# Kernel tuning notes

Hardware: AMD Instinct MI355X
Metric: run time of the kernel (lower is better)

Reference implementation:

```python
"""One inference step of a 4-layer YOCO-style hybrid decoder trunk (prompt group + sample group, same weights).

Layer pattern (DEPTH=4): [A, A, B, B]. Every layer is a macaron block:
  x += 0.5 * SwiGLU1(rmsnorm(x));  x += mixer(rmsnorm(x));  x += 0.5 * SwiGLU2(rmsnorm(x))
Mixer A: short gated convolution  y = W_out( B * conv3( C * U ) ),  [B|C|U] = h @ W_in (one combined projection).
Mixer B: sliding-window (128) grouped-query attention with learned per-head sinks, partial rotary
  (first quarter of head dims, theta 5e5) and QK RMS-norm. The K/V of both B layers is ONE shared
  K/V computed once from the residual stream after the last A layer (incl. its channel mixers).

Inputs:
  x_prompt   (BATCH, SEQ, D_MODEL)            positions 0..SEQ-1
  x_sample   (DEC_BATCH, DEC_SEQ, D_MODEL)    positions PAST_LEN..PAST_LEN+DEC_SEQ-1
  state_conv (N_A, DEC_BATCH, CONV_W-1, D_MODEL)  last 2 conv-input rows (C*U) per A layer
  cache_k    (DEC_BATCH, W_BUF, N_KV_HEADS, HEAD_DIM)  shared window K (normed, rotated), positions PAST_LEN-W_BUF..PAST_LEN-1
  cache_v    (DEC_BATCH, W_BUF, N_KV_HEADS, HEAD_DIM)  shared window V
  + weights.
Output tuple:
  (y_prompt (BATCH, SEQ, D_MODEL),
   y_sample (DEC_BATCH, DEC_SEQ, D_MODEL),
   new_state_conv_prompt (N_A, BATCH, CONV_W-1, D_MODEL),
   new_cache_k_prompt (BATCH, W_BUF, N_KV_HEADS, HEAD_DIM),
   new_cache_v_prompt (BATCH, W_BUF, N_KV_HEADS, HEAD_DIM),
   new_state_conv_sample (N_A, DEC_BATCH, CONV_W-1, D_MODEL),
   new_cache_k_sample (DEC_BATCH, W_BUF, N_KV_HEADS, HEAD_DIM),
   new_cache_v_sample (DEC_BATCH, W_BUF, N_KV_HEADS, HEAD_DIM))
"""
import math
import jax, jax.numpy as jnp
from jax import lax

D_MODEL = 1024
BATCH = 2
SEQ = 8192
DEPTH = 4
DEC_BATCH = 128
DEC_SEQ = 1
PAST_LEN = 8192

N_A = DEPTH // 2
N_B = DEPTH - N_A
CONV_W = 3
N_HEADS = 16
N_KV_HEADS = 4
HEAD_DIM = D_MODEL // N_HEADS
GROUP = N_HEADS // N_KV_HEADS
ROT_DIM = HEAD_DIM // 4
ROPE_THETA = 500000.0
WINDOW = 128
BLOCK = 128
D_FF = 2816
EPS = 1e-6
W_BUF = min(WINDOW, PAST_LEN)


def _rmsnorm(x, g):
    xf = x.astype(jnp.float32)
    y = xf * lax.rsqrt(jnp.mean(xf * xf, axis=-1, keepdims=True) + EPS)
    return (y * g.astype(jnp.float32)).astype(x.dtype)


def _swiglu(h, w_gate, w_up, w_down):
    return (jax.nn.silu(h @ w_gate) * (h @ w_up)) @ w_down


def _rope(x, pos):
    half = ROT_DIM // 2
    inv_freq = ROPE_THETA ** (-jnp.arange(0, ROT_DIM, 2, dtype=jnp.float32) / ROT_DIM)
    ang = pos.astype(jnp.float32)[:, None] * inv_freq[None, :]
    cos = jnp.cos(ang)[:, None, :]
    sin = jnp.sin(ang)[:, None, :]
    xr = x[..., :ROT_DIM].astype(jnp.float32)
    x1, x2 = xr[..., :half], xr[..., half:]
    rot = jnp.concatenate([x1 * cos - x2 * sin, x2 * cos + x1 * sin], axis=-1)
    return jnp.concatenate([rot.astype(x.dtype), x[..., ROT_DIM:]], axis=-1)


def _short_conv_mixer(h, conv_state, w_in, w_conv, w_out):
    S = h.shape[1]
    b, c, u = jnp.split(h @ w_in, 3, axis=-1)
    cu = c * u
    ext = jnp.concatenate([conv_state.astype(cu.dtype), cu], axis=1)
    conv = sum(w_conv[j] * ext[:, j:j + S] for j in range(CONV_W))
    y = (b * conv) @ w_out
    return y, ext[:, -(CONV_W - 1):]


def _shared_kv(x, pos, g_kv, w_kv, g_knorm):
    B, S, _ = x.shape
    kv = _rmsnorm(x, g_kv) @ w_kv
    k, v = jnp.split(kv, 2, axis=-1)
    k = k.reshape(B, S, N_KV_HEADS, HEAD_DIM)
    v = v.reshape(B, S, N_KV_HEADS, HEAD_DIM)
    k = _rope(_rmsnorm(k, g_knorm), pos)
    return k, v


def _queries(h, pos, w_q, g_qnorm):
    B, S, _ = h.shape
    q = (h @ w_q).reshape(B, S, N_HEADS, HEAD_DIM)
    return _rope(_rmsnorm(q, g_qnorm), pos)


def _sink_weights(s, valid, sinks):
    sk = sinks.astype(jnp.float32).reshape(N_KV_HEADS, GROUP)[:, :, None, None]
    s = jnp.where(valid, s, -jnp.inf)
    m = jnp.maximum(jnp.max(s, axis=-1, keepdims=True), sk)
    p = jnp.exp(s - m)
    return p / (jnp.sum(p, axis=-1, keepdims=True) + jnp.exp(sk - m))


def _banded_window_attention(q, k, v, sinks):
    B, S, _, _ = q.shape
    nblk = S // BLOCK
    qb = q.reshape(B, nblk, BLOCK, N_KV_HEADS, GROUP, HEAD_DIM)
    kb = k.reshape(B, nblk, BLOCK, N_KV_HEADS, HEAD_DIM)
    vb = v.reshape(B, nblk, BLOCK, N_KV_HEADS, HEAD_DIM)
    kk = jnp.concatenate([jnp.concatenate([jnp.zeros_like(kb[:, :1]), kb[:, :-1]], axis=1), kb], axis=2)
    vv = jnp.concatenate([jnp.concatenate([jnp.zeros_like(vb[:, :1]), vb[:, :-1]], axis=1), vb], axis=2)
    s = jnp.einsum('bnqhgd,bnshd->bnhgqs', qb, kk).astype(jnp.float32) * (1.0 / math.sqrt(HEAD_DIM))
    qi = jnp.arange(BLOCK)[:, None] + BLOCK
    kj = jnp.arange(2 * BLOCK)[None, :]
    rel = qi - kj
    band = (rel >= 0) & (rel < WINDOW)
    kpos = (jnp.arange(nblk)[:, None, None] - 1) * BLOCK + kj[None]
    valid = (band[None] & (kpos >= 0))[None, :, None, None]
    w = _sink_weights(s, valid, sinks)
    o = jnp.einsum('bnhgqs,bnshd->bnqhgd', w.astype(v.dtype), vv)
    return o.reshape(B, S, N_HEADS * HEAD_DIM)


def _cached_window_attention(q, k_new, v_new, cache_k, cache_v, sinks):
    Bd, Sd, _, _ = q.shape
    kk = jnp.concatenate([cache_k.astype(k_new.dtype), k_new], axis=1)
    vv = jnp.concatenate([cache_v.astype(v_new.dtype), v_new], axis=1)
    qg = q.reshape(Bd, Sd, N_KV_HEADS, GROUP, HEAD_DIM)
    s = jnp.einsum('bqhgd,bshd->bhgqs', qg, kk).astype(jnp.float32) * (1.0 / math.sqrt(HEAD_DIM))
    qpos = PAST_LEN + jnp.arange(Sd)
    kpos = jnp.concatenate([PAST_LEN - W_BUF + jnp.arange(W_BUF), PAST_LEN + jnp.arange(Sd)])
    rel = qpos[:, None] - kpos[None, :]
    valid = ((rel >= 0) & (rel < WINDOW))[None, None, None]
    w = _sink_weights(s, valid, sinks)
    o = jnp.einsum('bhgqs,bshd->bqhgd', w.astype(vv.dtype), vv)
    return o.reshape(Bd, Sd, N_HEADS * HEAD_DIM)


def _trunk(x, pos, conv_in, cache_k, cache_v,
           g_ffn1, w_ffn1_gate, w_ffn1_up, w_ffn1_down, g_mix,
           g_ffn2, w_ffn2_gate, w_ffn2_up, w_ffn2_down,
           w_in_a, conv_w, w_out_a, g_kv, w_kv, g_knorm,
           w_q, g_qnorm, sinks, w_o):
    new_conv = []
    k = v = None
    for i in range(DEPTH):
        if i == N_A:
            k, v = _shared_kv(x, pos, g_kv, w_kv, g_knorm)
        x = x + 0.5 * _swiglu(_rmsnorm(x, g_ffn1[i]), w_ffn1_gate[i], w_ffn1_up[i], w_ffn1_down[i])
        h = _rmsnorm(x, g_mix[i])
        if i < N_A:
            y, st = _short_conv_mixer(h, conv_in[i], w_in_a[i], conv_w[i], w_out_a[i])
            new_conv.append(st)
        else:
            j = i - N_A
            q = _queries(h, pos, w_q[j], g_qnorm[j])
            if cache_k is None:
                o = _banded_window_attention(q, k, v, sinks[j])
            else:
                o = _cached_window_attention(q, k, v, cache_k, cache_v, sinks[j])
            y = o @ w_o[j]
        x = x + y
        x = x + 0.5 * _swiglu(_rmsnorm(x, g_ffn2[i]), w_ffn2_gate[i], w_ffn2_up[i], w_ffn2_down[i])
    if cache_k is None:
        kb, vb = k[:, -W_BUF:], v[:, -W_BUF:]
    else:
        kb = jnp.concatenate([cache_k.astype(k.dtype), k], axis=1)[:, -W_BUF:]
        vb = jnp.concatenate([cache_v.astype(v.dtype), v], axis=1)[:, -W_BUF:]
    return x, jnp.stack(new_conv), kb, vb


def setup_inputs(seed: int = 0) -> dict:
    key = jax.random.key(seed)
    ks = jax.random.split(key, 24)

    def nrm(k, shape, scale):
        return jax.random.normal(k, shape, jnp.float32) * scale

    HKV = N_KV_HEADS * HEAD_DIM
    HQ = N_HEADS * HEAD_DIM
    return {
        "x_prompt": nrm(ks[0], (BATCH, SEQ, D_MODEL), 1.0),
        "x_sample": nrm(ks[1], (DEC_BATCH, DEC_SEQ, D_MODEL), 1.0),
        "state_conv": nrm(ks[2], (N_A, DEC_BATCH, CONV_W - 1, D_MODEL), 1.0),
        "cache_k": nrm(ks[3], (DEC_BATCH, W_BUF, N_KV_HEADS, HEAD_DIM), 1.0),
        "cache_v": nrm(ks[4], (DEC_BATCH, W_BUF, N_KV_HEADS, HEAD_DIM), 1.0),
        "g_ffn1": 1.0 + nrm(ks[5], (DEPTH, D_MODEL), 0.02),
        "w_ffn1_gate": nrm(ks[6], (DEPTH, D_MODEL, D_FF), D_MODEL ** -0.5),
        "w_ffn1_up": nrm(ks[7], (DEPTH, D_MODEL, D_FF), D_MODEL ** -0.5),
        "w_ffn1_down": nrm(ks[8], (DEPTH, D_FF, D_MODEL), D_FF ** -0.5),
        "g_mix": 1.0 + nrm(ks[9], (DEPTH, D_MODEL), 0.02),
        "g_ffn2": 1.0 + nrm(ks[10], (DEPTH, D_MODEL), 0.02),
        "w_ffn2_gate": nrm(ks[11], (DEPTH, D_MODEL, D_FF), D_MODEL ** -0.5),
        "w_ffn2_up": nrm(ks[12], (DEPTH, D_MODEL, D_FF), D_MODEL ** -0.5),
        "w_ffn2_down": nrm(ks[13], (DEPTH, D_FF, D_MODEL), D_FF ** -0.5),
        "w_in_a": nrm(ks[14], (N_A, D_MODEL, 3 * D_MODEL), D_MODEL ** -0.5),
        "conv_w": nrm(ks[15], (N_A, CONV_W, D_MODEL), CONV_W ** -0.5),
        "w_out_a": nrm(ks[16], (N_A, D_MODEL, D_MODEL), D_MODEL ** -0.5),
        "g_kv": 1.0 + nrm(ks[17], (D_MODEL,), 0.02),
        "w_kv": nrm(ks[18], (D_MODEL, 2 * HKV), D_MODEL ** -0.5),
        "g_knorm": 1.0 + nrm(ks[19], (HEAD_DIM,), 0.02),
        "w_q": nrm(ks[20], (N_B, D_MODEL, HQ), D_MODEL ** -0.5),
        "g_qnorm": 1.0 + nrm(ks[21], (N_B, HEAD_DIM), 0.02),
        "sinks": nrm(ks[22], (N_B, N_HEADS), 1.0),
        "w_o": nrm(ks[23], (N_B, HQ, D_MODEL), HQ ** -0.5),
    }


def reference(x_prompt, x_sample, state_conv, cache_k, cache_v,
              g_ffn1, w_ffn1_gate, w_ffn1_up, w_ffn1_down, g_mix,
              g_ffn2, w_ffn2_gate, w_ffn2_up, w_ffn2_down,
              w_in_a, conv_w, w_out_a, g_kv, w_kv, g_knorm,
              w_q, g_qnorm, sinks, w_o):
    weights = (g_ffn1, w_ffn1_gate, w_ffn1_up, w_ffn1_down, g_mix,
               g_ffn2, w_ffn2_gate, w_ffn2_up, w_ffn2_down,
               w_in_a, conv_w, w_out_a, g_kv, w_kv, g_knorm,
               w_q, g_qnorm, sinks, w_o)
    pos_p = jnp.arange(SEQ, dtype=jnp.int32)
    conv0 = jnp.zeros((N_A, x_prompt.shape[0], CONV_W - 1, D_MODEL), x_prompt.dtype)
    y_prompt, conv_p, k_p, v_p = _trunk(x_prompt, pos_p, conv0, None, None, *weights)
    pos_s = PAST_LEN + jnp.arange(x_sample.shape[1], dtype=jnp.int32)
    y_sample, conv_s, k_s, v_s = _trunk(x_sample, pos_s, state_conv, cache_k, cache_v, *weights)
    return (y_prompt, y_sample, conv_p, k_p, v_p, conv_s, k_s, v_s)
```

## Files before the change

### kernel.hip

```cpp
#include <hip/hip_runtime.h>
#include <hip/hip_cooperative_groups.h>
#include <cstdio>
#include <cstdint>
namespace cg = cooperative_groups;
#define N_LAUNCH_PER_PHASE 0
namespace pg8 {
#define PG8_LAS __attribute__((address_space(3)))
typedef unsigned short bf16_t;
typedef short bf16x8 __attribute__((ext_vector_type(8)));
typedef float f32x4 __attribute__((ext_vector_type(4)));
typedef unsigned u32x4 __attribute__((ext_vector_type(4)));
constexpr int BM = 256, BK = 64, HALF = 128, HTB = HALF * BK * 2  , STAGE_BYTES = 8 * HTB, NXCD = 8, WGM = 8;

__host__ __device__ __forceinline__ int lds_byte(int r, int c) { const int st = (r >> 4) * 2 + (c >> 5), rr = r & 15, cc = c & 31, ob = rr * 64 + cc * 2; return st * 1024 + (ob ^ (((ob >> 9) & 1) << 5)); }
__host__ __device__ __forceinline__ void stage_rc(int b, int& R, int& C) { const int st = b / 1024, sb = b % 1024, swz = sb ^ (((sb >> 9) & 1) << 5); R = (st >> 1) * 16 + swz / 64; C = (st & 1) * 32 + (swz % 64) / 2; }
__host__ __device__ __forceinline__ int perm32(int rho) { const int n = rho >> 4, i = rho & 15; return 8 * (i >> 2) + 4 * n + (i & 3); }

struct Unit { int pm, pn; };
struct Gemm { const bf16_t* A; const bf16_t* Bt; int M, N, K; };

struct StaticOrder {
    int nM, nN, nwg, G, c;
    __host__ __device__ void init(int M, int N, int G_, int c_) { nM = M / BM; nN = N / BM; nwg = nM * nN; G = G_; c = c_; }
    __host__ __device__ bool next(int i, Unit& u) const {
        const long L = (long)i * G + c; if (L >= nwg) return false;
        int wgid = (int)L; { const int q = nwg / NXCD, r = nwg % NXCD, xcd = wgid % NXCD, off = wgid / NXCD; wgid = (xcd < r ? xcd * (q + 1) : r * (q + 1) + (xcd - r) * q) + off; }
        const int nig = WGM * nN, gid = wgid / nig, fm = gid * WGM, gsz = (nM - fm) < WGM ? (nM - fm) : WGM;
        u.pm = fm + ((wgid % nig) % gsz); u.pn = (wgid % nig) / gsz; return true;
    }
    __device__ __forceinline__ void a_ready(const Unit&) const {}
    __device__ __forceinline__ void done(const Unit&) const {}
};

__device__ __forceinline__ unsigned cvt_pk_bf16(float lo, float hi) { unsigned r; asm volatile("v_cvt_pk_bf16_f32 %0, %1, %2" : "=v"(r) : "v"(lo), "v"(hi)); return r; }
#define PG8_EPI_CALL __device__ __forceinline__ void operator()(const f32x4 (&acc)[2][2][4][2], const Unit& u, int wr, int wc, int fr, int fq) const { \
        const int row0 = u.pm * BM + wr * 64 + fr; \
        _Pragma("unroll") for (int ai = 0; ai < 2; ++ai) _Pragma("unroll") for (int m = 0; m < 4; ++m) { \
            const f32x4 v[2][2] = {{acc[ai][0][m][0], acc[ai][0][m][1]}, {acc[ai][1][m][0], acc[ai][1][m][1]}}; \
            row(row0 + ai * HALF + m * 16, v, u.pn, wc, fr, fq); } }
typedef unsigned u32x2 __attribute__((ext_vector_type(2)));
constexpr int ROWS_REAL = 16512, ROWS_PROMPT = 16384, DM = 1024, DFF = 2816;
__device__ __forceinline__ float row_rstd(const float* ssq, int row) { return __builtin_amdgcn_rsqf(ssq[row] * (1.0f / 1024.0f) + 1e-6f); }
__device__ __forceinline__ float silu_mul(float g, float u) { return g * __builtin_amdgcn_rcpf(1.0f + __expf(-g)) * u; }

struct EpiSwiGLU {
    static constexpr bool PERM = true, AFTER_DRAIN = false;
    bf16_t* H; const float* ssq;
    __device__ __forceinline__ void row(const int row, const f32x4 (&v)[2][2], int pn, int wc, int fr, int fq) const {
        const float r = row_rstd(ssq, row);
        const f32x4 g0 = v[0][0] * r, g1 = v[0][1] * r, u0 = v[1][0] * r, u1 = v[1][1] * r;
        u32x4 w;
        w.x = cvt_pk_bf16(silu_mul(g0[0], u0[0]), silu_mul(g0[1], u0[1])); w.y = cvt_pk_bf16(silu_mul(g0[2], u0[2]), silu_mul(g0[3], u0[3]));
        w.z = cvt_pk_bf16(silu_mul(g1[0], u1[0]), silu_mul(g1[1], u1[1])); w.w = cvt_pk_bf16(silu_mul(g1[2], u1[2]), silu_mul(g1[3], u1[3]));
        *(u32x4*)(H + (size_t)row * DFF + pn * 128 + wc * 32 + 8 * fq) = w;
    }
    PG8_EPI_CALL
};

struct EpiResid {
    static constexpr bool PERM = false, AFTER_DRAIN = false;
    float* X; bf16_t* XB; float* ssq_next; float scale;
    __device__ __forceinline__ void row(const int row, const f32x4 (&v)[2][2], int pn, int wc, int fr, int fq) const {
        const int col0 = pn * BM + wc * 32 + 4 * fq; float ss = 0.f;
#pragma unroll
        for (int bj = 0; bj < 2; ++bj)
#pragma unroll
            for (int n = 0; n < 2; ++n) {
                const size_t off = (size_t)row * DM + col0 + bj * HALF + n * 16;
                f32x4 x = *(const f32x4*)(X + off); x = x + v[bj][n] * scale; *(f32x4*)(X + off) = x;
                u32x2 w; w.x = cvt_pk_bf16(x[0], x[1]); w.y = cvt_pk_bf16(x[2], x[3]); *(u32x2*)(XB + off) = w;
                ss += (x[0] * x[0] + x[1] * x[1]) + (x[2] * x[2] + x[3] * x[3]);
            }
        ss += __shfl_xor(ss, 16); ss += __shfl_xor(ss, 32);
        if (fq == 0) __hip_atomic_fetch_add(ssq_next + row, ss, __ATOMIC_RELAXED, __HIP_MEMORY_SCOPE_AGENT);
    }
    PG8_EPI_CALL
};

struct EpiInProj {
    static constexpr bool PERM = true, AFTER_DRAIN = false;
    bf16_t* CU; bf16_t* BZ; const float* ssq;
    __device__ __forceinline__ void row(const int row, const f32x4 (&v)[2][2], int pn, int wc, int fr, int fq) const {
        const float r = row_rstd(ssq, row);
        if (pn < 8) {
            const float r2 = r * r; const f32x4 p0 = v[0][0] * v[1][0] * r2, p1 = v[0][1] * v[1][1] * r2;
            u32x4 w; w.x = cvt_pk_bf16(p0[0], p0[1]); w.y = cvt_pk_bf16(p0[2], p0[3]); w.z = cvt_pk_bf16(p1[0], p1[1]); w.w = cvt_pk_bf16(p1[2], p1[3]);
            *(u32x4*)(CU + (size_t)row * DM + pn * 128 + wc * 32 + 8 * fq) = w;
        } else {
#pragma unroll
            for (int bj = 0; bj < 2; ++bj) {
                const f32x4 p0 = v[bj][0] * r, p1 = v[bj][1] * r;
                u32x4 w; w.x = cvt_pk_bf16(p0[0], p0[1]); w.y = cvt_pk_bf16(p0[2], p0[3]); w.z = cvt_pk_bf16(p1[0], p1[1]); w.w = cvt_pk_bf16(p1[2], p1[3]);
                *(u32x4*)(BZ + (size_t)row * DM + (pn - 8) * BM + bj * HALF + wc * 32 + 8 * fq) = w;
            }
        }
    }
    PG8_EPI_CALL
};

__device__ __forceinline__ void head_norm_rope(f32x4 (&v)[2][2], const f32x4 (&g)[2][2], int pos, int fq) {
    float ss = 0.f;
#pragma unroll
    for (int bj = 0; bj < 2; ++bj)
#pragma unroll
        for (int n = 0; n < 2; ++n) ss += (v[bj][n][0] * v[bj][n][0] + v[bj][n][1] * v[bj][n][1]) + (v[bj][n][2] * v[bj][n][2] + v[bj][n][3] * v[bj][n][3]);
    ss += __shfl_xor(ss, 16); ss += __shfl_xor(ss, 32);
    const float hr = __builtin_amdgcn_rsqf(ss * (1.0f / 64.0f) + 1e-6f);
#pragma unroll
    for (int bj = 0; bj < 2; ++bj)
#pragma unroll
        for (int n = 0; n < 2; ++n) v[bj][n] = v[bj][n] * hr * g[bj][n];
    const f32x4 x = v[0][0]; f32x4 o;
    const bool lo = (fq & 1) == 0;
    const float f0 = lo ? 1.0f : 0.001414213562373095f, f1 = lo ? 0.19392274474868576f : 0.0002742481756762073f;
    const float f2 = lo ? 0.03760603093086393f : 5.318295896944988e-05f, f3 = lo ? 0.007292664737217109f : 1.031338537721246e-05f;
    const float fr4[4] = {f0, f1, f2, f3};
#pragma unroll
    for (int e = 0; e < 4; ++e) {
        const float partner = __shfl_xor(x[e], 32);
        const float ang = (float)pos * fr4[e];
        double rev = (double)ang * 0.15915494309189535; rev -= __builtin_floor(rev);
        const float rv = (float)rev; const float s = __builtin_amdgcn_sinf(rv), c = __builtin_amdgcn_cosf(rv);
        o[e] = (fq < 2) ? (x[e] * c - partner * s) : (x[e] * c + partner * s);
    }
    v[0][0] = o;
}
__device__ __forceinline__ int row_pos(int row) { return row < ROWS_PROMPT ? (row & 8191) : 8192; }

struct EpiQ {
    static constexpr bool PERM = false, AFTER_DRAIN = false;
    bf16_t* Qb; const float* ssq; const float* gq;
    __device__ __forceinline__ void row(const int row, const f32x4 (&vin)[2][2], int pn, int wc, int fr, int fq) const {
        const int colh = pn * BM + 64 * wc + 4 * fq; const float r = row_rstd(ssq, row);
        f32x4 g[2][2], v[2][2];
#pragma unroll
        for (int bj = 0; bj < 2; ++bj)
#pragma unroll
            for (int n = 0; n < 2; ++n) { g[bj][n] = *(const f32x4*)(gq + 32 * bj + 16 * n + 4 * fq); v[bj][n] = vin[bj][n] * r; }
        head_norm_rope(v, g, row_pos(row), fq);
#pragma unroll
        for (int bj = 0; bj < 2; ++bj)
#pragma unroll
            for (int n = 0; n < 2; ++n) { const f32x4 x = v[bj][n] * 0.125f; u32x2 w; w.x = cvt_pk_bf16(x[0], x[1]); w.y = cvt_pk_bf16(x[2], x[3]);
                *(u32x2*)(Qb + (size_t)row * DM + colh + 32 * bj + 16 * n) = w; }
    }
    PG8_EPI_CALL
};

struct EpiKV {
    static constexpr bool PERM = false, AFTER_DRAIN = false;
    bf16_t* Kb; bf16_t* Vt; const float* ssq; const float* gk; float* ckp; float* cvp; float* cks; float* cvs;
    __device__ __forceinline__ void row(const int row, const f32x4 (&vin)[2][2], int pn, int wc, int fr, int fq) const {
        const int colh = 64 * wc + 4 * fq; const bool isk = (pn == 0); const float r = row_rstd(ssq, row);
        f32x4 g[2][2], v[2][2];
#pragma unroll
        for (int bj = 0; bj < 2; ++bj)
#pragma unroll
            for (int n = 0; n < 2; ++n) { g[bj][n] = *(const f32x4*)(gk + 32 * bj + 16 * n + 4 * fq); v[bj][n] = vin[bj][n] * r; }
        if (isk) head_norm_rope(v, g, row_pos(row), fq);
        float* cache = nullptr;
        if (row >= ROWS_PROMPT) cache = (isk ? cks : cvs) + ((size_t)(row - ROWS_PROMPT) * 128 + 127) * 256;
        else { const int t = row & 8191, b = row >> 13; if (t >= 8192 - 128) cache = (isk ? ckp : cvp) + ((size_t)b * 128 + (t - (8192 - 128))) * 256; }
#pragma unroll
        for (int bj = 0; bj < 2; ++bj)
#pragma unroll
            for (int n = 0; n < 2; ++n) {
                const f32x4 x = v[bj][n]; const int c = colh + 32 * bj + 16 * n;
                if (cache) *(f32x4*)(cache + c) = x;
                if (row < ROWS_PROMPT) {
                    if (isk) { u32x2 w; w.x = cvt_pk_bf16(x[0], x[1]); w.y = cvt_pk_bf16(x[2], x[3]); *(u32x2*)(Kb + (size_t)row * 256 + c) = w; }
                    else { const int t = row & 8191, b = row >> 13; const int d = 4 * fq + 32 * bj + 16 * n;
                        bf16_t* vp = Vt + ((size_t)(b * 4 + wc) * 64 + d) * 8192 + t;
                        const unsigned w0 = cvt_pk_bf16(x[0], x[1]), w1 = cvt_pk_bf16(x[2], x[3]);
                        vp[0] = (bf16_t)(w0 & 0xffffu); vp[8192] = (bf16_t)(w0 >> 16); vp[2 * 8192] = (bf16_t)(w1 & 0xffffu); vp[3 * 8192] = (bf16_t)(w1 >> 16); }
                }
            }
    }
    PG8_EPI_CALL
};
template <class Epi, class Sched, bool ALIGN_EPI = false, bool SP2 = false>
__device__ __forceinline__ void gemm_phase(const int tid, PG8_LAS unsigned char* lds, const Gemm g, const Sched& S, const Epi& E) {
    const int wid = __builtin_amdgcn_readfirstlane(tid >> 6), lane = tid & 63, wr = wid >> 2, wc = wid & 3, fr = lane & 15, fq = lane >> 4;
    const int K = g.K, nt = K / BK;
    unsigned voffA[2], voffB[2];
#pragma unroll
    for (int i = 0; i < 2; ++i) { int R, C; stage_rc(tid * 16 + i * 8192, R, C); const int Rb = Epi::PERM ? ((R & ~31) + perm32(R & 31)) : R;
        voffA[i] = (unsigned)(R * K + C) * 2u; voffB[i] = (unsigned)(Rb * K + C) * 2u; }
    const size_t kstep = (size_t)(BK * 2);
    const size_t hstep = (size_t)HALF * K * 2;
    const size_t tstep = 2 * hstep;
    const unsigned ldsw = (unsigned)wid * 1024u;
    const int aoff = lds_byte(wr * 64 + fr, fq * 8), boff = lds_byte(wc * 32 + fr, fq * 8);
#define PG8_SA(b, h) (((b) * 2 + (h)) * HTB)
#define PG8_SB(b, h) ((4 + (b) * 2 + (h)) * HTB)
#define PG8_STAGE(bufoff, gbase, voff) do { _Pragma("unroll") for (int _i = 0; _i < 2; ++_i) \
        __builtin_amdgcn_global_load_lds((const unsigned*)((const char*)(gbase) + (voff)[_i]), (PG8_LAS unsigned*)(lds + (bufoff) + ldsw + _i * 8192), 16, 0, 0); } while (0)
#define PG8_LDA(dst, b, h) do { _Pragma("unroll") for (int m = 0; m < 4; ++m) _Pragma("unroll") for (int k = 0; k < 2; ++k) dst[m][k] = *(const PG8_LAS bf16x8*)(lds + PG8_SA(b, h) + aoff + m * 2048 + k * 1024); } while (0)
#define PG8_LDB(dst, b, h) do { _Pragma("unroll") for (int n = 0; n < 2; ++n) _Pragma("unroll") for (int k = 0; k < 2; ++k) dst[n][k] = *(const PG8_LAS bf16x8*)(lds + PG8_SB(b, h) + boff + n * 2048 + k * 1024); } while (0)
#define PG8_MMA(ai, bj, At, Bt) do { __builtin_amdgcn_s_setprio(1); _Pragma("unroll") for (int m = 0; m < 4; ++m) _Pragma("unroll") for (int n = 0; n < 2; ++n) _Pragma("unroll") for (int k = 0; k < 2; ++k) \
        acc[ai][bj][m][n] = __builtin_amdgcn_mfma_f32_16x16x32_bf16(Bt[n][k], At[m][k], acc[ai][bj][m][n], 0, 0, 0); __builtin_amdgcn_s_setprio(0); } while (0)
#define PG8_WAIT_V(n) asm volatile("s_waitcnt vmcnt(" #n ")" ::: "memory")
#define PG8_WAIT_L(n) asm volatile("s_waitcnt lgkmcnt(" #n ")" ::: "memory")
#define PG8_BAR __builtin_amdgcn_s_barrier()
#define PG8_SCHED __builtin_amdgcn_sched_barrier(0)
    Unit cur, nxt; int ui = 0;
    if (!S.next(0, cur)) return;
    f32x4 acc[2][2][4][2];
#pragma unroll
    for (int a = 0; a < 2; ++a)
#pragma unroll
        for (int b = 0; b < 2; ++b)
#pragma unroll
            for (int m = 0; m < 4; ++m)
#pragma unroll
                for (int n = 0; n < 2; ++n) acc[a][b][m][n] = (f32x4){0.f, 0.f, 0.f, 0.f};
    bf16x8 At[4][2], B0[2][2], B1[2][2];
    const char* cA = (const char*)g.A + (size_t)cur.pm * tstep; const char* cB = (const char*)g.Bt + (size_t)cur.pn * tstep;
    S.a_ready(cur);
    if constexpr (SP2) {
        PG8_STAGE(PG8_SB(0, 0), cB, voffB); PG8_STAGE(PG8_SB(0, 1), cB + hstep, voffB); PG8_STAGE(PG8_SA(0, 0), cA, voffA); PG8_STAGE(PG8_SA(0, 1), cA + hstep, voffA);
        if (wr == 1) PG8_BAR;
        PG8_WAIT_V(2); PG8_BAR;
        PG8_STAGE(PG8_SB(1, 0), cB + kstep, voffB); PG8_STAGE(PG8_SA(1, 0), cA + kstep, voffA); PG8_STAGE(PG8_SB(1, 1), cB + hstep + kstep, voffB);
        PG8_WAIT_V(6); PG8_BAR;
    } else {
        PG8_STAGE(PG8_SB(0, 0), cB, voffB); PG8_STAGE(PG8_SA(0, 0), cA, voffA); PG8_STAGE(PG8_SB(0, 1), cB + hstep, voffB); PG8_STAGE(PG8_SA(0, 1), cA + hstep, voffA);
        if (wr == 1) PG8_BAR;
        PG8_WAIT_V(4); PG8_BAR;
        PG8_STAGE(PG8_SB(1, 0), cB + kstep, voffB); PG8_STAGE(PG8_SA(1, 0), cA + kstep, voffA); PG8_STAGE(PG8_SB(1, 1), cB + hstep + kstep, voffB);
        PG8_WAIT_V(6); PG8_BAR;
    }
    for (;;) {
        const bool has_next = S.next(ui + 1, nxt);
        const char* nA = has_next ? (const char*)g.A + (size_t)nxt.pm * tstep : cA; const char* nB = has_next ? (const char*)g.Bt + (size_t)nxt.pn * tstep : cB;
        for (int t = 0; t < nt; t += 2) {
            const bool last = (t == nt - 2);
            const char* a1 = cA + (size_t)(t + 1) * kstep;
            const char* a2 = last ? nA : cA + (size_t)(t + 2) * kstep; const char* b2 = last ? nB : cB + (size_t)(t + 2) * kstep;
            const char* a3 = a2 + kstep; const char* b3 = b2 + kstep;
            if (last && has_next) S.a_ready(nxt);
            if constexpr (SP2) {
            PG8_LDB(B0, 0, 0); PG8_LDB(B1, 0, 1); PG8_SCHED; PG8_LDA(At, 0, 0); PG8_STAGE(PG8_SA(1, 1), a1 + hstep, voffA);
            PG8_WAIT_V(8); PG8_WAIT_L(0); PG8_BAR; PG8_MMA(0, 0, At, B0); PG8_MMA(0, 1, At, B1); PG8_BAR; PG8_SCHED;
            PG8_LDA(At, 0, 1); PG8_STAGE(PG8_SB(0, 0), b2, voffB); PG8_STAGE(PG8_SB(0, 1), b2 + hstep, voffB); PG8_STAGE(PG8_SA(0, 0), a2, voffA);
            PG8_WAIT_V(8); PG8_WAIT_L(0); PG8_BAR; PG8_MMA(1, 0, At, B0); PG8_MMA(1, 1, At, B1); PG8_BAR; PG8_SCHED;
            PG8_LDB(B0, 1, 0); PG8_LDB(B1, 1, 1); PG8_SCHED; PG8_LDA(At, 1, 0); PG8_STAGE(PG8_SA(0, 1), a2 + hstep, voffA);
            PG8_WAIT_V(8); PG8_WAIT_L(0); PG8_BAR; PG8_MMA(0, 0, At, B0); PG8_MMA(0, 1, At, B1); PG8_BAR; PG8_SCHED;
            PG8_LDA(At, 1, 1); PG8_STAGE(PG8_SB(1, 0), b3, voffB); PG8_STAGE(PG8_SB(1, 1), b3 + hstep, voffB); PG8_STAGE(PG8_SA(1, 0), a3, voffA);
            PG8_WAIT_V(8); PG8_WAIT_L(0); PG8_BAR; PG8_MMA(1, 0, At, B0); PG8_MMA(1, 1, At, B1); PG8_BAR; PG8_SCHED;
            } else {
            PG8_LDB(B0, 0, 0); PG8_SCHED; PG8_LDA(At, 0, 0); PG8_STAGE(PG8_SA(1, 1), a1 + hstep, voffA);
            PG8_WAIT_L(8); PG8_BAR; PG8_WAIT_L(0); PG8_MMA(0, 0, At, B0); PG8_BAR; PG8_SCHED;
            PG8_LDB(B1, 0, 1); PG8_STAGE(PG8_SB(0, 0), b2, voffB);
            PG8_BAR; PG8_WAIT_L(0); PG8_MMA(0, 1, At, B1); PG8_BAR;
            PG8_LDA(At, 0, 1); PG8_STAGE(PG8_SA(0, 0), a2, voffA);
            PG8_BAR; PG8_WAIT_L(0); PG8_MMA(1, 0, At, B0); PG8_BAR; PG8_SCHED;
            PG8_STAGE(PG8_SB(0, 1), b2 + hstep, voffB);
            PG8_WAIT_V(6); PG8_BAR; PG8_MMA(1, 1, At, B1); PG8_BAR;
            PG8_LDB(B0, 1, 0); PG8_SCHED; PG8_LDA(At, 1, 0); PG8_STAGE(PG8_SA(0, 1), a2 + hstep, voffA);
            PG8_WAIT_L(8); PG8_BAR; PG8_WAIT_L(0); PG8_MMA(0, 0, At, B0); PG8_BAR; PG8_SCHED;
            PG8_LDB(B1, 1, 1); PG8_STAGE(PG8_SB(1, 0), b3, voffB);
            PG8_BAR; PG8_WAIT_L(0); PG8_MMA(0, 1, At, B1); PG8_BAR;
            PG8_LDA(At, 1, 1); PG8_STAGE(PG8_SA(1, 0), a3, voffA);
            PG8_BAR; PG8_WAIT_L(0); PG8_MMA(1, 0, At, B0); PG8_BAR; PG8_SCHED;
            PG8_STAGE(PG8_SB(1, 1), b3 + hstep, voffB);
            PG8_WAIT_V(6); PG8_BAR; PG8_MMA(1, 1, At, B1); PG8_BAR;
            }
        }
        if constexpr (ALIGN_EPI) { if (wr == 0) PG8_BAR; }
        if constexpr (!Epi::AFTER_DRAIN) { E(acc, cur, wr, wc, fr, fq); S.done(cur); }
        if (!has_next) break;
#pragma unroll
        for (int a = 0; a < 2; ++a)
#pragma unroll
            for (int b = 0; b < 2; ++b)
#pragma unroll
                for (int m = 0; m < 4; ++m)
#pragma unroll
                    for (int n = 0; n < 2; ++n) acc[a][b][m][n] = (f32x4){0.f, 0.f, 0.f, 0.f};
        cur = nxt; cA = nA; cB = nB; ++ui;
        if constexpr (ALIGN_EPI) { if (wr == 1) PG8_BAR; }
    }
    PG8_WAIT_V(0);
    if constexpr (!ALIGN_EPI) { if (wr == 0) PG8_BAR; }
    PG8_BAR;
    if constexpr (Epi::AFTER_DRAIN) { E.fused(acc, cur, wr, wc, fr, fq, lds, wid, lane); S.done(cur); }
#undef PG8_SA
#undef PG8_SB
#undef PG8_STAGE
#undef PG8_LDA
#undef PG8_LDB
#undef PG8_MMA
#undef PG8_WAIT_V
#undef PG8_WAIT_L
#undef PG8_BAR
#undef PG8_SCHED
}
}
#define LAS __attribute__((address_space(3)))
typedef unsigned short bf16;
typedef float f32x4 __attribute__((ext_vector_type(4)));
typedef unsigned u32x4 __attribute__((ext_vector_type(4)));
typedef unsigned u32x2 __attribute__((ext_vector_type(2)));
typedef short bf16x8 __attribute__((ext_vector_type(8)));
typedef short s16x4 __attribute__((ext_vector_type(4)));
#define LDS_WAIT() asm volatile("s_waitcnt lgkmcnt(0)" ::: "memory")

constexpr int D = 1024, FF = 2816, SEQ = 8192, MP = 16384, NSMP = 128, MR = 16512, MPAD = 16640;
constexpr int NWAVES = 8, NTHREADS = 512, LDS_BYTES = 147456;
#ifndef N_LAUNCH_PER_PHASE
#define N_LAUNCH_PER_PHASE 0
#endif
enum { I_XP = 0, I_XS, I_SCONV, I_CK, I_CV, I_GF1, I_W1G, I_W1U, I_W1D, I_GMIX, I_GF2, I_W2G, I_W2U, I_W2D, I_WINA, I_CONVW, I_WOUTA, I_GKV, I_WKV, I_GKN, I_WQ, I_GQN, I_SINKS, I_WO, N_IN };
constexpr size_t O_YP = 0, O_YS = 16777216, O_CONVP = 16908288, O_KP = 16916480, O_VP = 16982016, O_CONVS = 17047552, O_KS = 17571840, O_VS = 21766144, O_END = 25960448;
constexpr size_t MiB = 1u << 20;
constexpr size_t WS_SSQ = 0;
constexpr size_t SZ_WGU = (size_t)2 * FF * D * 2, SZ_WD = (size_t)D * FF * 2;
constexpr size_t WS_WGU = 1 * MiB;
constexpr size_t WS_WD = WS_WGU + 8 * SZ_WGU;
constexpr size_t WS_WIN = WS_WD + 8 * SZ_WD;
constexpr size_t WS_WOUT = WS_WIN + 2 * (size_t)3 * D * D * 2;
constexpr size_t WS_WKV = WS_WOUT + 2 * (size_t)D * D * 2;
constexpr size_t WS_WQ = WS_WKV + (size_t)512 * D * 2;
constexpr size_t WS_WO = WS_WQ + 2 * (size_t)D * D * 2;
constexpr size_t WS_XB = WS_WO + 2 * (size_t)D * D * 2;
constexpr size_t SZ_ACT = (size_t)MPAD * D * 2;
constexpr size_t WS_H = WS_XB + SZ_ACT;
constexpr size_t WS_KB = WS_H + (size_t)MPAD * FF * 2;
constexpr size_t WS_VT = WS_KB + (size_t)MP * 256 * 2;
constexpr size_t WS_END = WS_VT + (size_t)MP * 256 * 2;
static_assert(2 * SZ_ACT <= (size_t)MPAD * FF * 2, "overlays fit in H");

struct Args { const float* in[N_IN]; float* out; unsigned char* ws; int ph_lo, ph_hi; };
typedef const __attribute__((address_space(4))) Args* ArgsP;

__device__ __forceinline__ unsigned f2bf(float f) { unsigned u = __builtin_bit_cast(unsigned, f); return (u + 0x7fffu + ((u >> 16) & 1u)) >> 16; }
__device__ __forceinline__ unsigned pk2(float lo, float hi) { return f2bf(lo) | (f2bf(hi) << 16); }
__device__ __forceinline__ float bf2f(unsigned short b) { return __builtin_bit_cast(float, (unsigned)b << 16); }
__device__ __forceinline__ float bflo(unsigned w) { return __builtin_bit_cast(float, w << 16); }
__device__ __forceinline__ float bfhi(unsigned w) { return __builtin_bit_cast(float, w & 0xffff0000u); }
__device__ __forceinline__ float wave_sum(float v) {
#pragma unroll
    for (int o = 1; o < 64; o <<= 1) v += __shfl_xor(v, o);
    return v;
}
__device__ __forceinline__ float wave_max(float v) {
#pragma unroll
    for (int o = 1; o < 64; o <<= 1) v = fmaxf(v, __shfl_xor(v, o));
    return v;
}

__device__ __forceinline__ int rowmap(int mode, int n) {
    if (mode == 0) return n;
    if (mode == 1) return ((n >> 7) << 8) + (n & 127);
    if (mode == 2) return ((n >> 7) << 8) + 128 + (n & 127);
    if (mode == 3) {
        if (n < 1024) return 2048 + n;
        const int j = (n - 1024) & 1023; return ((j >> 7) << 8) + ((n >= 2048) ? 128 : 0) + (j & 127);
    }
    return (n & ~255) + (((n & 63) >> 5) << 7) + (((n >> 6) & 3) << 5) + (n & 31);
}
struct Job { const float* src; bf16* dst; const float* g; int K, N, mode; };
__device__ __forceinline__ Job get_job(ArgsP a, int j) {
    Job J; unsigned char* ws = a->ws;
    if (j < 24) {
        const int l = j / 6, r = j % 6, f = r / 3, t = r % 3;
        if (t < 2) { J.src = a->in[(f ? I_W2G : I_W1G) + t] + (size_t)l * D * FF; J.K = D; J.N = FF; J.dst = (bf16*)(ws + WS_WGU + (size_t)(2 * l + f) * SZ_WGU);
            J.g = a->in[f ? I_GF2 : I_GF1] + l * D; J.mode = 1 + t; }
        else { J.src = a->in[f ? I_W2D : I_W1D] + (size_t)l * FF * D; J.K = FF; J.N = D; J.dst = (bf16*)(ws + WS_WD + (size_t)(2 * l + f) * SZ_WD); J.g = nullptr; J.mode = 0; }
    } else if (j < 28) {
        const int i = (j - 24) >> 1, t = (j - 24) & 1;
        if (t == 0) { J.src = a->in[I_WINA] + (size_t)i * D * 3 * D; J.K = D; J.N = 3 * D; J.dst = (bf16*)(ws + WS_WIN + (size_t)i * 3 * D * D * 2); J.g = a->in[I_GMIX] + i * D; J.mode = 3; }
        else { J.src = a->in[I_WOUTA] + (size_t)i * D * D; J.K = D; J.N = D; J.dst = (bf16*)(ws + WS_WOUT + (size_t)i * D * D * 2); J.g = nullptr; J.mode = 0; }
    } else if (j == 28) {
        J.src = a->in[I_WKV]; J.K = D; J.N = 512; J.dst = (bf16*)(ws + WS_WKV); J.g = a->in[I_GKV]; J.mode = 4;
    } else {
        const int i = (j - 29) >> 1, t = (j - 29) & 1;
        if (t == 0) { J.src = a->in[I_WQ] + (size_t)i * D * D; J.K = D; J.N = D; J.dst = (bf16*)(ws + WS_WQ + (size_t)i * D * D * 2); J.g = a->in[I_GMIX] + (2 + i) * D; J.mode = 4; }
        else { J.src = a->in[I_WO] + (size_t)i * D * D; J.K = D; J.N = D; J.dst = (bf16*)(ws + WS_WO + (size_t)i * D * D * 2); J.g = nullptr; J.mode = 0; }
    }
    return J;
}
constexpr int NJOBS = 33;
__device__ __forceinline__ void transpose_item(const Job& J, int item, int lane) {
    const int nn = J.N >> 6, kb = item / nn, nb = item - kb * nn, k0 = kb * 32, n = nb * 64 + lane;
    const float* src = J.src + (size_t)k0 * J.N + n;
    float w[32];
#pragma unroll
    for (int j = 0; j < 32; ++j) w[j] = __builtin_nontemporal_load(src + (size_t)j * J.N);
    if (J.g) {
#pragma unroll
        for (int j = 0; j < 32; ++j) w[j] *= J.g[k0 + j];
    }
    bf16* dst = J.dst + (size_t)rowmap(J.mode, n) * J.K + k0;
#pragma unroll
    for (int c = 0; c < 4; ++c) { u32x4 o; o.x = pk2(w[8 * c], w[8 * c + 1]); o.y = pk2(w[8 * c + 2], w[8 * c + 3]); o.z = pk2(w[8 * c + 4], w[8 * c + 5]); o.w = pk2(w[8 * c + 6], w[8 * c + 7]);
        *(u32x4*)(dst + 8 * c) = o; }
}
__device__ __forceinline__ void prologue(ArgsP a, LAS unsigned char* lds, int gw, int ngw, int lane, int wave) {
    int base = 0;
    for (int j = 0; j < NJOBS; ++j) {
        const Job J = get_job(a, j); const int nitems = (J.K / 32) * (J.N / 64);
        int first = gw - (base % ngw); if (first < 0) first += ngw;
        for (int it = first; it < nitems; it += ngw) transpose_item(J, it, lane);
        base += nitems;
    }
    float* X = a->out; bf16* XB = (bf16*)(a->ws + WS_XB); float* ssq = (float*)(a->ws + WS_SSQ);
    for (int m = gw; m < MPAD; m += ngw) {
        u32x2* o8 = (u32x2*)(XB + (size_t)m * D) + lane;
        if (m < MR) {
            const float* src = (m < MP) ? a->in[I_XP] + (size_t)m * D : a->in[I_XS] + (size_t)(m - MP) * D;
            const f32x4* xr = (const f32x4*)src + lane; f32x4* xo = (f32x4*)(X + (size_t)m * D) + lane; float s = 0.f;
#pragma unroll
            for (int j = 0; j < 4; ++j) { const f32x4 v = xr[64 * j]; xo[64 * j] = v; s += (v[0] * v[0] + v[1] * v[1]) + (v[2] * v[2] + v[3] * v[3]);
                u32x2 w; w.x = pk2(v[0], v[1]); w.y = pk2(v[2], v[3]); o8[64 * j] = w; }
            s = wave_sum(s); if (lane == 0) ssq[m] = s;
        } else {
#pragma unroll
            for (int j = 0; j < 4; ++j) o8[64 * j] = (u32x2){0u, 0u};
            if (lane == 0) ssq[m] = 0.f;
        }
    }
    const int gt = gw * 64 + lane, ngt = ngw * 64;
    for (int i = gt; i < 12 * MPAD; i += ngt) ssq[MPAD + i] = 0.f;
    for (int i = gt; i < 2 * NSMP * 127 * 64; i += ngt) {
        const int which = i / (NSMP * 127 * 64), r = i % (NSMP * 127 * 64), b = r / (127 * 64), q = r % (127 * 64), jrow = q >> 6, c4 = q & 63;
        const f32x4 v = *((const f32x4*)(a->in[which ? I_CV : I_CK] + ((size_t)b * 128 + jrow + 1) * 256) + c4);
        *((f32x4*)(a->out + (which ? O_VS : O_KS) + ((size_t)b * 128 + jrow) * 256) + c4) = v;
    }
}

__device__ __forceinline__ void unpack8(const u32x4 w, float (&f)[8]) { f[0] = bflo(w.x); f[1] = bfhi(w.x); f[2] = bflo(w.y); f[3] = bfhi(w.y); f[4] = bflo(w.z); f[5] = bfhi(w.z); f[6] = bflo(w.w); f[7] = bfhi(w.w); }
__device__ __forceinline__ void conv_phase(ArgsP a, int layer, int gt, int ngt) {
    const bf16* CU = (const bf16*)(a->ws + WS_H); bf16* BZ = (bf16*)(a->ws + WS_H + SZ_ACT);
    const float* cw = a->in[I_CONVW] + (size_t)layer * 3 * D; const float* st = a->in[I_SCONV] + (size_t)layer * NSMP * 2 * D;
    float* convp = a->out + O_CONVP + (size_t)layer * 2 * 2 * D; float* convs = a->out + O_CONVS + (size_t)layer * NSMP * 2 * D;
    for (int idx = gt; idx < MR * 128; idx += ngt) {
        const int row = idx >> 7, c8 = (idx & 127) * 8;
        float b[8], c2[8], c1[8], c0[8];
        unpack8(*(const u32x4*)(BZ + (size_t)row * D + c8), b); unpack8(*(const u32x4*)(CU + (size_t)row * D + c8), c2);
        if (row < MP) {
            const int t = row & 8191;
            if (t >= 1) unpack8(*(const u32x4*)(CU + (size_t)(row - 1) * D + c8), c1); else { for (int e = 0; e < 8; ++e) c1[e] = 0.f; }
            if (t >= 2) unpack8(*(const u32x4*)(CU + (size_t)(row - 2) * D + c8), c0); else { for (int e = 0; e < 8; ++e) c0[e] = 0.f; }
            if (t >= 8190) { float* o = convp + ((size_t)(row >> 13) * 2 + (t - 8190)) * D + c8; *(f32x4*)o = (f32x4){c2[0], c2[1], c2[2], c2[3]}; *(f32x4*)(o + 4) = (f32x4){c2[4], c2[5], c2[6], c2[7]}; }
        } else {
            const int bs = row - MP; const float* s0 = st + ((size_t)bs * 2) * D + c8;
            const f32x4 a0 = *(const f32x4*)s0, a1 = *(const f32x4*)(s0 + 4), b0 = *(const f32x4*)(s0 + D), b1 = *(const f32x4*)(s0 + D + 4);
#pragma unroll
            for (int e = 0; e < 4; ++e) { c0[e] = a0[e]; c0[4 + e] = a1[e]; c1[e] = b0[e]; c1[4 + e] = b1[e]; }
            float* o = convs + ((size_t)bs * 2) * D + c8;
            *(f32x4*)o = b0; *(f32x4*)(o + 4) = b1; *(f32x4*)(o + D) = (f32x4){c2[0], c2[1], c2[2], c2[3]}; *(f32x4*)(o + D + 4) = (f32x4){c2[4], c2[5], c2[6], c2[7]};
        }
        const f32x4 w0a = *(const f32x4*)(cw + c8), w0b = *(const f32x4*)(cw + c8 + 4), w1a = *(const f32x4*)(cw + D + c8), w1b = *(const f32x4*)(cw + D + c8 + 4), w2a = *(const f32x4*)(cw + 2 * D + c8), w2b = *(const f32x4*)(cw + 2 * D + c8 + 4);
        float z[8];
#pragma unroll
        for (int e = 0; e < 4; ++e) { z[e] = b[e] * (w0a[e] * c0[e] + w1a[e] * c1[e] + w2a[e] * c2[e]); z[4 + e] = b[4 + e] * (w0b[e] * c0[4 + e] + w1b[e] * c1[4 + e] + w2b[e] * c2[4 + e]); }
        u32x4 w; w.x = pk2(z[0], z[1]); w.y = pk2(z[2], z[3]); w.z = pk2(z[4], z[5]); w.w = pk2(z[6], z[7]);
        *(u32x4*)(BZ + (size_t)row * D + c8) = w;
    }
}

constexpr int KROW = 144, VROW = 560, KL_BYTES = 272 * KROW, VT_OFF = 40960, VT_BYTES = 64 * VROW, SMP_OFF = 81920;
static_assert(KL_BYTES <= VT_OFF && VT_OFF + VT_BYTES <= SMP_OFF, "attention LDS map");
__device__ __forceinline__ void attn_phase(ArgsP a, int j, LAS unsigned char* lds, int tid, int lane, int wave, int bid, int G) {
    const bf16* Qb = (const bf16*)(a->ws + WS_H); bf16* Ob = (bf16*)(a->ws + WS_H + SZ_ACT);
    const bf16* Kb = (const bf16*)(a->ws + WS_KB); const bf16* Vt = (const bf16*)(a->ws + WS_VT);
    const float* sinks = a->in[I_SINKS] + j * 16;
    const int fr = lane & 15, fq = lane >> 4;
    for (int unit = bid; unit < 512; unit += G) {
        const int b = unit >> 8, kvh = (unit >> 6) & 3, qblk = unit & 63, t0 = qblk * 128;
        __syncthreads();
        for (int c = tid; c < 272 * 8; c += NTHREADS) { const int row = c >> 3, ch = c & 7, t = t0 - 128 + row;
            u32x4 v = (u32x4){0u, 0u, 0u, 0u}; if (row < 256 && t >= 0) v = *(const u32x4*)(Kb + ((size_t)b * SEQ + t) * 256 + kvh * 64 + ch * 8);
            *(LAS u32x4*)(lds + row * KROW + ch * 16) = v; }
        for (int c = tid; c < 64 * 34; c += NTHREADS) { const int d = c / 34, ch = c % 34, t = t0 - 128 + ch * 8;
            u32x4 v = (u32x4){0u, 0u, 0u, 0u}; if (ch < 32 && t >= 0) v = *(const u32x4*)(Vt + ((size_t)(b * 4 + kvh) * 64 + d) * SEQ + t);
            *(LAS u32x4*)(lds + VT_OFF + d * VROW + ch * 16) = v; }
        __syncthreads();
        const int head = kvh * 4 + (wave >> 1); const float sink = sinks[head];
        for (int qt = 0; qt < 4; ++qt) {
            const int q0 = (wave & 1) * 64 + qt * 16, cb = q0 >> 4;
            const size_t grow = (size_t)b * SEQ + t0 + q0 + fr;
            const bf16x8 qf0 = *(const bf16x8*)(Qb + grow * D + head * 64 + fq * 8), qf1 = *(const bf16x8*)(Qb + grow * D + head * 64 + 32 + fq * 8);
            f32x4 s[10];
#pragma unroll
            for (int c = 0; c < 10; ++c) {
                const LAS unsigned char* kp = lds + (16 * (cb + c) + fr) * KROW + fq * 16;
                f32x4 acc = (f32x4){0.f, 0.f, 0.f, 0.f};
                acc = __builtin_amdgcn_mfma_f32_16x16x32_bf16(*(const LAS bf16x8*)kp, qf0, acc, 0, 0, 0);
                acc = __builtin_amdgcn_mfma_f32_16x16x32_bf16(*(const LAS bf16x8*)(kp + 64), qf1, acc, 0, 0, 0);
                s[c] = acc;
            }
            const int qi = q0 + fr; float mx = -INFINITY;
#pragma unroll
            for (int c = 0; c < 10; ++c)
#pragma unroll
                for (int i = 0; i < 4; ++i) { const int kj = 16 * (cb + c) + 4 * fq + i; const bool ok = (kj >= qi + 1) && (kj <= qi + 128) && (qblk > 0 || kj >= 128);
                    s[c][i] = ok ? s[c][i] : -INFINITY; mx = fmaxf(mx, s[c][i]); }
            mx = fmaxf(mx, __shfl_xor(mx, 16)); mx = fmaxf(mx, __shfl_xor(mx, 32)); mx = fmaxf(mx, sink);
            float sum = 0.f;
#pragma unroll
            for (int c = 0; c < 10; ++c)
#pragma unroll
                for (int i = 0; i < 4; ++i) { const float p = __expf(s[c][i] - mx); s[c][i] = p; sum += p; }
            sum += __shfl_xor(sum, 16); sum += __shfl_xor(sum, 32);
            const float inv = 1.0f / (sum + __expf(sink - mx));
            bf16x8 pb[5];
#pragma unroll
            for (int pp = 0; pp < 5; ++pp) { u32x4 w; w.x = pk2(s[2 * pp][0], s[2 * pp][1]); w.y = pk2(s[2 * pp][2], s[2 * pp][3]); w.z = pk2(s[2 * pp + 1][0], s[2 * pp + 1][1]); w.w = pk2(s[2 * pp + 1][2], s[2 * pp + 1][3]);
                pb[pp] = __builtin_bit_cast(bf16x8, w); }
#pragma unroll
            for (int dt = 0; dt < 4; ++dt) {
                f32x4 o = (f32x4){0.f, 0.f, 0.f, 0.f};
#pragma unroll
                for (int pp = 0; pp < 5; ++pp) {
                    const LAS unsigned char* vp = lds + VT_OFF + (16 * dt + fr) * VROW + (16 * (cb + 2 * pp) + 4 * fq) * 2;
                    const u32x2 lo = *(const LAS u32x2*)vp, hi = *(const LAS u32x2*)(vp + 32);
                    const u32x4 av = (u32x4){lo.x, lo.y, hi.x, hi.y};
                    o = __builtin_amdgcn_mfma_f32_16x16x32_bf16(__builtin_bit_cast(bf16x8, av), pb[pp], o, 0, 0, 0);
                }
                o = o * inv; u32x2 w; w.x = pk2(o[0], o[1]); w.y = pk2(o[2], o[3]);
                *(u32x2*)(Ob + grow * D + head * 64 + 16 * dt + 4 * fq) = w;
            }
        }
    }
    __syncthreads();
    LAS float* wq = (LAS float*)(lds + SMP_OFF + wave * 1024); LAS float* wsc = wq + 64;
    for (int task = bid * NWAVES + wave; task < NSMP * 16; task += G * NWAVES) {
        const int b = task >> 4, h = task & 15, kvh = h >> 2; const float sink = sinks[h];
        const size_t qoff = (size_t)(MP + b) * D + h * 64;
        wq[lane] = bf2f(Qb[qoff + lane]);
        LDS_WAIT();
        const int sub = lane >> 4, dq = lane & 15;
        const f32x4 q4 = *(const LAS f32x4*)(wq + 4 * dq);
        const float* ks = a->out + O_KS + (size_t)b * 128 * 256 + kvh * 64; const float* vs = a->out + O_VS + (size_t)b * 128 * 256 + kvh * 64;
        for (int it = 0; it < 32; ++it) { const int key = it * 4 + sub; const f32x4 k4 = *(const f32x4*)(ks + (size_t)key * 256 + 4 * dq);
            float p = (q4[0] * k4[0] + q4[1] * k4[1]) + (q4[2] * k4[2] + q4[3] * k4[3]);
            p += __shfl_xor(p, 1); p += __shfl_xor(p, 2); p += __shfl_xor(p, 4); p += __shfl_xor(p, 8);
            if (dq == 0) wsc[key] = p; }
        LDS_WAIT();
        const float s0 = wsc[lane], s1 = wsc[lane + 64];
        const float mx = fmaxf(wave_max(fmaxf(s0, s1)), sink);
        const float p0 = __expf(s0 - mx), p1 = __expf(s1 - mx);
        const float inv = 1.0f / (wave_sum(p0 + p1) + __expf(sink - mx));
        LDS_WAIT();
        wsc[lane] = p0; wsc[lane + 64] = p1;
        LDS_WAIT();
        float o = 0.f;
#pragma unroll 8
        for (int key = 0; key < 128; ++key) o += wsc[key] * vs[(size_t)key * 256 + lane];
        Ob[qoff + lane] = (bf16)f2bf(o * inv);
        LDS_WAIT();
    }
}
#define RLX_AGENT __ATOMIC_RELAXED, __HIP_MEMORY_SCOPE_AGENT
constexpr size_t WS_BAR = 896 * 1024;
constexpr int MISC_OFF = 131072 + 64;
#define XB_TMO      128
#define XB_XCNT(j)  (256  + 64 * (j))
#define XB_XSUB(j)  (1280 + 64 * (j))
#define XB_XGEN(j)  (2304 + 64 * (j))
#define XB_TOP      3328
#define XB_TOPGEN   3392
#define XCD_BAR_WORDS 3456
#define XB_SPIN_CAP (1u << 18)

__device__ __forceinline__ unsigned xb_ld(unsigned* p)              { return __hip_atomic_load(p, __ATOMIC_RELAXED, __HIP_MEMORY_SCOPE_AGENT); }
__device__ __forceinline__ unsigned xb_add(unsigned* p, unsigned v) { return __hip_atomic_fetch_add(p, v, __ATOMIC_RELAXED, __HIP_MEMORY_SCOPE_AGENT); }
__device__ __forceinline__ unsigned xb_xcc_id() { return (unsigned)__builtin_amdgcn_s_getreg((3 << 11) | 20) & 0xFu; }
#define XB_SPIN(cond, bar) do { unsigned _sp = 0; while (cond) { __builtin_amdgcn_s_sleep(1); \
    if ((++_sp & 255u) == 0u) { if (xb_ld(&(bar)[XB_TMO])) break; if (_sp > XB_SPIN_CAP) { atomicAdd(&(bar)[XB_TMO], 1u); break; } } } } while (0)

struct XcdBarrier {
    unsigned* bar; unsigned x;
    volatile LAS unsigned* st;
};

__device__ __forceinline__ XcdBarrier xcd_barrier_post(unsigned* bar, volatile LAS unsigned* st) {
    XcdBarrier b; b.bar = bar; b.x = xb_xcc_id(); b.st = st;
    if (threadIdx.x == 0) (void)xb_add(&bar[XB_XCNT(b.x)], 1u);
    return b;
}
__device__ __forceinline__ void xcd_barrier_complete(unsigned* bar, unsigned x, unsigned& nloc, unsigned& nx) {
    const unsigned G = gridDim.x * gridDim.y * gridDim.z;
    unsigned sum, cnt, mine, sp = 0u;
    for (;;) {
        sum = 0u; cnt = 0u; mine = 0u;
#pragma unroll
        for (unsigned j = 0; j < 16; ++j) { const unsigned c = xb_ld(&bar[XB_XCNT(j)]); sum += c; cnt += (c > 0u) ? 1u : 0u; mine = (j == x) ? c : mine; }
        if (sum == G) break;
        __builtin_amdgcn_s_sleep(1);
        if ((++sp & 255u) == 0u) { if (xb_ld(&bar[XB_TMO])) break; if (sp > XB_SPIN_CAP) { atomicAdd(&bar[XB_TMO], 1u); break; } }
    }
    nloc = mine > 0u ? mine : 1u; nx = cnt > 0u ? cnt : 1u;
}

__device__ __forceinline__ void xcd_barrier(const XcdBarrier& b) {
    asm volatile("s_waitcnt vmcnt(0)" ::: "memory");
    __syncthreads();
    if (threadIdx.x == 0) {
        unsigned* bar = b.bar;
        __builtin_amdgcn_s_waitcnt(0);
        unsigned nloc = b.st[0], nx = b.st[1];
        if (nloc == 0u) { xcd_barrier_complete(bar, b.x, nloc, nx); b.st[0] = nloc; b.st[1] = nx; }
        const unsigned old = xb_add(&bar[XB_XSUB(b.x)], 1u);
        const unsigned gen = old / nloc;
        if (old + 1u == (gen + 1u) * nloc) {
            __builtin_amdgcn_fence(__ATOMIC_RELEASE, "agent");
            asm volatile("s_waitcnt vmcnt(0)" ::: "memory");
            const unsigned og = xb_add(&bar[XB_TOP], 1u);
            const unsigned tg = og / nx;
            if (og + 1u == (tg + 1u) * nx) xb_add(&bar[XB_TOPGEN], 1u);
            else XB_SPIN(xb_ld(&bar[XB_TOPGEN]) == tg, bar);
            __builtin_amdgcn_fence(__ATOMIC_ACQUIRE, "agent");
            xb_add(&bar[XB_XGEN(b.x)], 1u);
            asm volatile("s_waitcnt vmcnt(0)" ::: "memory");
        } else {
            XB_SPIN(xb_ld(&bar[XB_XGEN(b.x)]) == gen, bar);
            __builtin_amdgcn_fence(__ATOMIC_ACQUIRE, "agent");
            asm volatile("s_waitcnt vmcnt(0)" ::: "memory");
        }
    }
    __syncthreads();
}

#ifndef KMASK
#define KMASK 511
#endif
#ifndef DUPMASK
#define DUPMASK 0
#endif
constexpr int NSTEPS = 30;
template <class Epi>
__device__ __forceinline__ void run_gemm(int tid, int bid, int G, LAS unsigned char* lds, const bf16* A, const bf16* Bt, int M, int N, int K, const Epi& E) {
    pg8::Gemm g{A, Bt, M, N, K}; pg8::StaticOrder S; S.init(M, N, G, bid);
    pg8::gemm_phase<Epi, pg8::StaticOrder, true, true>(tid, lds, g, S, E);
}
template <class Epi>
__device__ __forceinline__ void sample_gemm(LAS unsigned char* lds, const bf16* A, const bf16* Bt, int N, int K, const Epi& E, int wg_first, int wg_count, int bid, int wave, int lane) {
    if (bid < wg_first) return;
    const int fr = lane & 15, fq = lane >> 4, ntasks = (N >> 8) * 32, kw = K >> 3;
    LAS float* part = (LAS float*)lds;
    for (int task = bid - wg_first; task < ntasks; task += wg_count) {
        const int rg = task & 7, wc = (task >> 3) & 3, pn = task >> 5;
        const bf16* ap = A + (size_t)(MP + 16 * rg + fr) * K + wave * kw + 8 * fq;
        const bf16* bp[2][2];
#pragma unroll
        for (int bj = 0; bj < 2; ++bj)
#pragma unroll
            for (int n = 0; n < 2; ++n) { const int wrow = pn * 256 + bj * 128 + wc * 32 + (Epi::PERM ? (8 * (fr >> 2) + 4 * n + (fr & 3)) : (16 * n + fr));
                bp[bj][n] = Bt + (size_t)wrow * K + wave * kw + 8 * fq; }
        f32x4 acc[2][2];
#pragma unroll
        for (int bj = 0; bj < 2; ++bj)
#pragma unroll
            for (int n = 0; n < 2; ++n) acc[bj][n] = (f32x4){0.f, 0.f, 0.f, 0.f};
#pragma unroll 4
        for (int k = 0; k < kw; k += 32) {
            const bf16x8 av = *(const bf16x8*)(ap + k);
#pragma unroll
            for (int bj = 0; bj < 2; ++bj)
#pragma unroll
                for (int n = 0; n < 2; ++n) acc[bj][n] = __builtin_amdgcn_mfma_f32_16x16x32_bf16(*(const bf16x8*)(bp[bj][n] + k), av, acc[bj][n], 0, 0, 0);
        }
#pragma unroll
        for (int bj = 0; bj < 2; ++bj)
#pragma unroll
            for (int n = 0; n < 2; ++n)
#pragma unroll
                for (int e = 0; e < 4; ++e) part[(wave * 16 + bj * 8 + n * 4 + e) * 64 + lane] = acc[bj][n][e];
        __syncthreads();
        if (wave == 0) {
            f32x4 v[2][2];
#pragma unroll
            for (int bj = 0; bj < 2; ++bj)
#pragma unroll
                for (int n = 0; n < 2; ++n)
#pragma unroll
                    for (int e = 0; e < 4; ++e) { float sacc = 0.f;
#pragma unroll
                        for (int w = 0; w < 8; ++w) sacc += part[(w * 16 + bj * 8 + n * 4 + e) * 64 + lane];
                        v[bj][n][e] = sacc; }
            E.row(MP + 16 * rg + fr, v, pn, wc, fr, fq);
        }
        __syncthreads();
    }
}
__global__ void __launch_bounds__(NTHREADS, 2) yoco_fwd(Args a) {
    extern __shared__ __attribute__((aligned(16))) unsigned char lds_raw[];
    LAS unsigned char* lds = (LAS unsigned char*)lds_raw;
    cg::grid_group grid = cg::this_grid();
    const int ph_hi = a.ph_hi;
    if (threadIdx.x < 64) ((volatile LAS unsigned*)(lds + 131072))[threadIdx.x] = 0u;
    __syncthreads();
    XcdBarrier bar; bar.bar = (unsigned*)(a.ws + WS_BAR); bar.x = 0; bar.st = (volatile LAS unsigned*)(lds + MISC_OFF);
    if (a.ph_lo > 0) bar = xcd_barrier_post((unsigned*)(a.ws + WS_BAR), (volatile LAS unsigned*)(lds + MISC_OFF));
    int rep = 0; bool posted = a.ph_lo > 0;
    for (int s = a.ph_lo; s < ph_hi; ) {
        ArgsP ap = (ArgsP)__builtin_amdgcn_kernarg_segment_ptr(); asm volatile("" : "+s"(ap));
        int tid = threadIdx.x; asm volatile("" : "+v"(tid));
        int bid = blockIdx.x, G = gridDim.x; asm volatile("" : "+s"(bid), "+s"(G));
        const int lane = tid & 63, wave = __builtin_amdgcn_readfirstlane(tid >> 6);
        const int gw = bid * NWAVES + wave, ngw = G * NWAVES, gt = bid * NTHREADS + tid, ngt = G * NTHREADS;
        unsigned char* ws = ap->ws;
        float* ssq = (float*)(ws + WS_SSQ); float* X = ap->out; bf16* XB = (bf16*)(ws + WS_XB); bf16* H = (bf16*)(ws + WS_H);
        bf16* CUQ = (bf16*)(ws + WS_H); bf16* BZO = (bf16*)(ws + WS_H + SZ_ACT);
        int kind, l = 0, f = 0;
        if (s == 0) kind = 0;
        else if (s == 15) kind = 9;
        else { const int r = (s < 15) ? s - 1 : s - 2; l = r / 7; const int jj = r % 7;
            if (jj == 0) { kind = 1; f = 0; } else if (jj == 1) { kind = 2; f = 0; } else if (jj == 5) { kind = 1; f = 1; } else if (jj == 6) { kind = 2; f = 1; }
            else kind = (l < 2 ? 3 : 6) + (jj - 2); }
        if (kind == 0 && rep == 0) { if (bid == 0) for (int i = tid; i < XCD_BAR_WORDS; i += NTHREADS) __hip_atomic_store((unsigned*)(ws + WS_BAR) + i, 0u, RLX_AGENT); }
        if (kind == 0 && (KMASK & 1)) prologue(ap, lds, gw, ngw, lane, wave);
        else if (kind == 1 && (KMASK & 2)) {
            pg8::EpiSwiGLU E{H, ssq + (size_t)(3 * l + 2 * f) * MPAD};
            const bf16* Bt = (const bf16*)(ws + WS_WGU + (size_t)(2 * l + f) * SZ_WGU);
            run_gemm(tid, bid, G, lds, XB, Bt, MP, 2 * FF, D, E);
            sample_gemm(lds, XB, Bt, 2 * FF, D, E, G / 2, G - G / 2, bid, wave, lane);
        } else if (kind == 2 && (KMASK & 4)) {
            pg8::EpiResid E{X, XB, ssq + (size_t)(3 * l + 2 * f + 1) * MPAD, 0.5f};
            const bf16* Bt = (const bf16*)(ws + WS_WD + (size_t)(2 * l + f) * SZ_WD);
            run_gemm(tid, bid, G, lds, H, Bt, MP, D, FF, E);
            sample_gemm(lds, H, Bt, D, FF, E, 0, G, bid, wave, lane);
        } else if (kind == 3 && (KMASK & 8)) {
            pg8::EpiInProj E{CUQ, BZO, ssq + (size_t)(3 * l + 1) * MPAD};
            const bf16* Bt = (const bf16*)(ws + WS_WIN + (size_t)l * 3 * D * D * 2);
            run_gemm(tid, bid, G, lds, XB, Bt, MP, 3 * D, D, E);
            sample_gemm(lds, XB, Bt, 3 * D, D, E, 0, G, bid, wave, lane);
        } else if (kind == 4 && (KMASK & 16)) conv_phase(ap, l, gt, ngt);
        else if ((kind == 5 || kind == 8) && (KMASK & 32)) {
            pg8::EpiResid E{X, XB, ssq + (size_t)(3 * l + 2) * MPAD, 1.0f};
            const bf16* Bt = (kind == 5) ? (const bf16*)(ws + WS_WOUT + (size_t)l * D * D * 2) : (const bf16*)(ws + WS_WO + (size_t)(l - 2) * D * D * 2);
            run_gemm(tid, bid, G, lds, BZO, Bt, MP, D, D, E);
            sample_gemm(lds, BZO, Bt, D, D, E, 0, G, bid, wave, lane);
        } else if (kind == 6 && (KMASK & 64)) {
            pg8::EpiQ E{CUQ, ssq + (size_t)(3 * l + 1) * MPAD, ap->in[I_GQN] + (l - 2) * 64};
            const bf16* Bt = (const bf16*)(ws + WS_WQ + (size_t)(l - 2) * D * D * 2);
            run_gemm(tid, bid, G, lds, XB, Bt, MP, D, D, E);
            sample_gemm(lds, XB, Bt, D, D, E, 0, G, bid, wave, lane);
        } else if (kind == 7 && (KMASK & 128)) attn_phase(ap, l - 2, lds, tid, lane, wave, bid, G);
        else if (kind == 9 && (KMASK & 256)) {
            pg8::EpiKV E{(bf16*)(ws + WS_KB), (bf16*)(ws + WS_VT), ssq + (size_t)6 * MPAD, ap->in[I_GKN], ap->out + O_KP, ap->out + O_VP, ap->out + O_KS, ap->out + O_VS};
            run_gemm(tid, bid, G, lds, XB, (const bf16*)(ws + WS_WKV), MP, 512, D, E);
            sample_gemm(lds, XB, (const bf16*)(ws + WS_WKV), 512, D, E, G / 2, G - G / 2, bid, wave, lane);
        }
        const bool again = ((DUPMASK >> kind) & 1) && rep == 0;
        if (again || s + 1 < ph_hi) {
            if (!posted) { grid.sync(); bar = xcd_barrier_post((unsigned*)(ws + WS_BAR), (volatile LAS unsigned*)(lds + MISC_OFF)); posted = true; }
            else xcd_barrier(bar);
        }
        if (again) rep = 1; else { rep = 0; ++s; }
    }
}

extern "C" void kernel_launch(void* const* d_in, const int* in_sizes, int n_in, void* d_out, int out_size, void* d_ws, size_t ws_size, hipStream_t stream) {
    static int grid = 0;
    if (grid == 0) {
        if (n_in != N_IN || (size_t)out_size != O_END || ws_size < WS_END) { fprintf(stderr, "kernel_launch: unexpected shapes: n_in %d out %d ws %zu (need %zu)\n", n_in, out_size, ws_size, (size_t)WS_END); grid = -1; return; }
        int dev = 0, cus = 0, per_cu = 0;
        hipGetDevice(&dev); hipDeviceGetAttribute(&cus, hipDeviceAttributeMultiprocessorCount, dev);
        if (hipFuncSetAttribute((const void*)yoco_fwd, hipFuncAttributeMaxDynamicSharedMemorySize, LDS_BYTES) != hipSuccess) { fprintf(stderr, "kernel_launch: hipFuncSetAttribute failed\n"); grid = -1; return; }
        if (hipOccupancyMaxActiveBlocksPerMultiprocessor(&per_cu, (const void*)yoco_fwd, NTHREADS, LDS_BYTES) != hipSuccess || per_cu < 1) { fprintf(stderr, "kernel_launch: occupancy query says %d\n", per_cu); per_cu = 1; }
        (void)hipGetLastError();
        grid = cus * 1;
    }
    if (grid < 0) return;
    Args a{};
    for (int i = 0; i < N_IN; ++i) a.in[i] = (const float*)d_in[i];
    a.out = (float*)d_out; a.ws = (unsigned char*)d_ws;
#if N_LAUNCH_PER_PHASE
    for (int s = 0; s < NSTEPS; ++s) { a.ph_lo = s; a.ph_hi = s + 1; hipLaunchKernelGGL(yoco_fwd, dim3(grid), dim3(NTHREADS), LDS_BYTES, stream, a); }
#else
    a.ph_lo = 0; a.ph_hi = NSTEPS;
    void* args[] = {&a};
    hipError_t e = hipLaunchCooperativeKernel((const void*)yoco_fwd, dim3(grid), dim3(NTHREADS), args, LDS_BYTES, stream);
    if (e != hipSuccess) fprintf(stderr, "kernel_launch: cooperative launch failed: %s (grid %d)\n", hipGetErrorString(e), grid);
#endif
}
```

Baseline: 3.526 ms.

## Enlarge attention query tiles, prefetch norm stats, and vectorise decode attention

```diff
diff --git a/kernel.hip b/kernel.hip
--- a/kernel.hip
+++ b/kernel.hip
@@ -33,34 +33,40 @@
 };
 
 __device__ __forceinline__ unsigned cvt_pk_bf16(float lo, float hi) { unsigned r; asm volatile("v_cvt_pk_bf16_f32 %0, %1, %2" : "=v"(r) : "v"(lo), "v"(hi)); return r; }
-#define PG8_EPI_CALL __device__ __forceinline__ void operator()(const f32x4 (&acc)[2][2][4][2], const Unit& u, int wr, int wc, int fr, int fq) const { \
+struct PrefS { float s[8]; };
+#define PG8_EPI_CALL(PREFB) typedef PrefS Pref; static constexpr bool PREF = PREFB; \
+    __device__ __forceinline__ void prefetch(Pref& pf, const Unit& u, int wr, int fr) const { \
+        if (ssq_ptr()) { _Pragma("unroll") for (int i = 0; i < 8; ++i) pf.s[i] = ssq_ptr()[u.pm * BM + wr * 64 + fr + (i >> 2) * HALF + (i & 3) * 16]; } } \
+    __device__ __forceinline__ void operator()(const f32x4 (&acc)[2][2][4][2], const Unit& u, int wr, int wc, int fr, int fq, Pref& pf) const { \
         const int row0 = u.pm * BM + wr * 64 + fr; \
+        if (!PREF) prefetch(pf, u, wr, fr); \
         _Pragma("unroll") for (int ai = 0; ai < 2; ++ai) _Pragma("unroll") for (int m = 0; m < 4; ++m) { \
             const f32x4 v[2][2] = {{acc[ai][0][m][0], acc[ai][0][m][1]}, {acc[ai][1][m][0], acc[ai][1][m][1]}}; \
-            row(row0 + ai * HALF + m * 16, v, u.pn, wc, fr, fq); } }
+            row(row0 + ai * HALF + m * 16, v, u.pn, wc, fr, fq, pf.s[ai * 4 + m]); } }
 typedef unsigned u32x2 __attribute__((ext_vector_type(2)));
 constexpr int ROWS_REAL = 16512, ROWS_PROMPT = 16384, DM = 1024, DFF = 2816;
-__device__ __forceinline__ float row_rstd(const float* ssq, int row) { return __builtin_amdgcn_rsqf(ssq[row] * (1.0f / 1024.0f) + 1e-6f); }
+__device__ __forceinline__ float rstd_from(float ssqv) { return __builtin_amdgcn_rsqf(ssqv * (1.0f / 1024.0f) + 1e-6f); }
 __device__ __forceinline__ float silu_mul(float g, float u) { return g * __builtin_amdgcn_rcpf(1.0f + __expf(-g)) * u; }
 
 struct EpiSwiGLU {
     static constexpr bool PERM = true, AFTER_DRAIN = false;
     bf16_t* H; const float* ssq;
-    __device__ __forceinline__ void row(const int row, const f32x4 (&v)[2][2], int pn, int wc, int fr, int fq) const {
-        const float r = row_rstd(ssq, row);
+    __device__ __forceinline__ void row(const int row, const f32x4 (&v)[2][2], int pn, int wc, int fr, int fq, float ssqv) const {
+        const float r = rstd_from(ssqv);
         const f32x4 g0 = v[0][0] * r, g1 = v[0][1] * r, u0 = v[1][0] * r, u1 = v[1][1] * r;
         u32x4 w;
         w.x = cvt_pk_bf16(silu_mul(g0[0], u0[0]), silu_mul(g0[1], u0[1])); w.y = cvt_pk_bf16(silu_mul(g0[2], u0[2]), silu_mul(g0[3], u0[3]));
         w.z = cvt_pk_bf16(silu_mul(g1[0], u1[0]), silu_mul(g1[1], u1[1])); w.w = cvt_pk_bf16(silu_mul(g1[2], u1[2]), silu_mul(g1[3], u1[3]));
         *(u32x4*)(H + (size_t)row * DFF + pn * 128 + wc * 32 + 8 * fq) = w;
     }
-    PG8_EPI_CALL
+    __device__ __forceinline__ const float* ssq_ptr() const { return ssq; }
+    PG8_EPI_CALL(true)
 };
 
 struct EpiResid {
     static constexpr bool PERM = false, AFTER_DRAIN = false;
     float* X; bf16_t* XB; float* ssq_next; float scale;
-    __device__ __forceinline__ void row(const int row, const f32x4 (&v)[2][2], int pn, int wc, int fr, int fq) const {
+    __device__ __forceinline__ void row(const int row, const f32x4 (&v)[2][2], int pn, int wc, int fr, int fq, float) const {
         const int col0 = pn * BM + wc * 32 + 4 * fq; float ss = 0.f;
 #pragma unroll
         for (int bj = 0; bj < 2; ++bj)
@@ -74,14 +80,15 @@
         ss += __shfl_xor(ss, 16); ss += __shfl_xor(ss, 32);
         if (fq == 0) __hip_atomic_fetch_add(ssq_next + row, ss, __ATOMIC_RELAXED, __HIP_MEMORY_SCOPE_AGENT);
     }
-    PG8_EPI_CALL
+    __device__ __forceinline__ const float* ssq_ptr() const { return nullptr; }
+    PG8_EPI_CALL(false)
 };
 
 struct EpiInProj {
     static constexpr bool PERM = true, AFTER_DRAIN = false;
     bf16_t* CU; bf16_t* BZ; const float* ssq;
-    __device__ __forceinline__ void row(const int row, const f32x4 (&v)[2][2], int pn, int wc, int fr, int fq) const {
-        const float r = row_rstd(ssq, row);
+    __device__ __forceinline__ void row(const int row, const f32x4 (&v)[2][2], int pn, int wc, int fr, int fq, float ssqv) const {
+        const float r = rstd_from(ssqv);
         if (pn < 8) {
             const float r2 = r * r; const f32x4 p0 = v[0][0] * v[1][0] * r2, p1 = v[0][1] * v[1][1] * r2;
             u32x4 w; w.x = cvt_pk_bf16(p0[0], p0[1]); w.y = cvt_pk_bf16(p0[2], p0[3]); w.z = cvt_pk_bf16(p1[0], p1[1]); w.w = cvt_pk_bf16(p1[2], p1[3]);
@@ -95,7 +102,8 @@
             }
         }
     }
-    PG8_EPI_CALL
+    __device__ __forceinline__ const float* ssq_ptr() const { return ssq; }
+    PG8_EPI_CALL(true)
 };
 
 __device__ __forceinline__ void head_norm_rope(f32x4 (&v)[2][2], const f32x4 (&g)[2][2], int pos, int fq) {
@@ -130,8 +138,8 @@
 struct EpiQ {
     static constexpr bool PERM = false, AFTER_DRAIN = false;
     bf16_t* Qb; const float* ssq; const float* gq;
-    __device__ __forceinline__ void row(const int row, const f32x4 (&vin)[2][2], int pn, int wc, int fr, int fq) const {
-        const int colh = pn * BM + 64 * wc + 4 * fq; const float r = row_rstd(ssq, row);
+    __device__ __forceinline__ void row(const int row, const f32x4 (&vin)[2][2], int pn, int wc, int fr, int fq, float ssqv) const {
+        const int colh = pn * BM + 64 * wc + 4 * fq; const float r = rstd_from(ssqv);
         f32x4 g[2][2], v[2][2];
 #pragma unroll
         for (int bj = 0; bj < 2; ++bj)
@@ -141,17 +149,18 @@
 #pragma unroll
         for (int bj = 0; bj < 2; ++bj)
 #pragma unroll
-            for (int n = 0; n < 2; ++n) { const f32x4 x = v[bj][n] * 0.125f; u32x2 w; w.x = cvt_pk_bf16(x[0], x[1]); w.y = cvt_pk_bf16(x[2], x[3]);
+            for (int n = 0; n < 2; ++n) { const f32x4 x = v[bj][n] * 0.18033688011112042f;   u32x2 w; w.x = cvt_pk_bf16(x[0], x[1]); w.y = cvt_pk_bf16(x[2], x[3]);
                 *(u32x2*)(Qb + (size_t)row * DM + colh + 32 * bj + 16 * n) = w; }
     }
-    PG8_EPI_CALL
+    __device__ __forceinline__ const float* ssq_ptr() const { return ssq; }
+    PG8_EPI_CALL(false)
 };
 
 struct EpiKV {
     static constexpr bool PERM = false, AFTER_DRAIN = false;
     bf16_t* Kb; bf16_t* Vt; const float* ssq; const float* gk; float* ckp; float* cvp; float* cks; float* cvs;
-    __device__ __forceinline__ void row(const int row, const f32x4 (&vin)[2][2], int pn, int wc, int fr, int fq) const {
-        const int colh = 64 * wc + 4 * fq; const bool isk = (pn == 0); const float r = row_rstd(ssq, row);
+    __device__ __forceinline__ void row(const int row, const f32x4 (&vin)[2][2], int pn, int wc, int fr, int fq, float ssqv) const {
+        const int colh = 64 * wc + 4 * fq; const bool isk = (pn == 0); const float r = rstd_from(ssqv);
         f32x4 g[2][2], v[2][2];
 #pragma unroll
         for (int bj = 0; bj < 2; ++bj)
@@ -176,7 +185,8 @@
                 }
             }
     }
-    PG8_EPI_CALL
+    __device__ __forceinline__ const float* ssq_ptr() const { return ssq; }
+    PG8_EPI_CALL(false)
 };
 template <class Epi, class Sched, bool ALIGN_EPI = false, bool SP2 = false>
 __device__ __forceinline__ void gemm_phase(const int tid, PG8_LAS unsigned char* lds, const Gemm g, const Sched& S, const Epi& E) {
@@ -205,6 +215,7 @@
 #define PG8_SCHED __builtin_amdgcn_sched_barrier(0)
     Unit cur, nxt; int ui = 0;
     if (!S.next(0, cur)) return;
+    typename Epi::Pref pf;
     f32x4 acc[2][2][4][2];
 #pragma unroll
     for (int a = 0; a < 2; ++a)
@@ -239,6 +250,7 @@
             const char* a2 = last ? nA : cA + (size_t)(t + 2) * kstep; const char* b2 = last ? nB : cB + (size_t)(t + 2) * kstep;
             const char* a3 = a2 + kstep; const char* b3 = b2 + kstep;
             if (last && has_next) S.a_ready(nxt);
+            if constexpr (Epi::PREF) { if (last) E.prefetch(pf, cur, wr, fr); }
             if constexpr (SP2) {
             PG8_LDB(B0, 0, 0); PG8_LDB(B1, 0, 1); PG8_SCHED; PG8_LDA(At, 0, 0); PG8_STAGE(PG8_SA(1, 1), a1 + hstep, voffA);
             PG8_WAIT_V(8); PG8_WAIT_L(0); PG8_BAR; PG8_MMA(0, 0, At, B0); PG8_MMA(0, 1, At, B1); PG8_BAR; PG8_SCHED;
@@ -268,7 +280,7 @@
             }
         }
         if constexpr (ALIGN_EPI) { if (wr == 0) PG8_BAR; }
-        if constexpr (!Epi::AFTER_DRAIN) { E(acc, cur, wr, wc, fr, fq); S.done(cur); }
+        if constexpr (!Epi::AFTER_DRAIN) { E(acc, cur, wr, wc, fr, fq, pf); S.done(cur); }
         if (!has_next) break;
 #pragma unroll
         for (int a = 0; a < 2; ++a)
@@ -335,7 +347,7 @@
 typedef const __attribute__((address_space(4))) Args* ArgsP;
 
 __device__ __forceinline__ unsigned f2bf(float f) { unsigned u = __builtin_bit_cast(unsigned, f); return (u + 0x7fffu + ((u >> 16) & 1u)) >> 16; }
-__device__ __forceinline__ unsigned pk2(float lo, float hi) { return f2bf(lo) | (f2bf(hi) << 16); }
+__device__ __forceinline__ unsigned pk2(float lo, float hi) { unsigned r; asm volatile("v_cvt_pk_bf16_f32 %0, %1, %2" : "=v"(r) : "v"(lo), "v"(hi)); return r; }
 __device__ __forceinline__ float bf2f(unsigned short b) { return __builtin_bit_cast(float, (unsigned)b << 16); }
 __device__ __forceinline__ float bflo(unsigned w) { return __builtin_bit_cast(float, w << 16); }
 __device__ __forceinline__ float bfhi(unsigned w) { return __builtin_bit_cast(float, w & 0xffff0000u); }
@@ -461,55 +473,61 @@
     }
 }
 
-constexpr int KROW = 144, VROW = 560, KL_BYTES = 272 * KROW, VT_OFF = 40960, VT_BYTES = 64 * VROW, SMP_OFF = 81920;
-static_assert(KL_BYTES <= VT_OFF && VT_OFF + VT_BYTES <= SMP_OFF, "attention LDS map");
+constexpr int KROW = 144, KWIN = 400, VROW = KWIN * 2 + 16, KL_BYTES = KWIN * KROW, VT_OFF = KL_BYTES, VT_BYTES = 64 * VROW, SMP_OFF = 110592;
+static_assert(VT_OFF % 16 == 0 && VROW % 16 == 0 && VT_OFF + VT_BYTES <= SMP_OFF && SMP_OFF + 8 * 1024 <= 131072, "attention LDS map");
 __device__ __forceinline__ void attn_phase(ArgsP a, int j, LAS unsigned char* lds, int tid, int lane, int wave, int bid, int G) {
     const bf16* Qb = (const bf16*)(a->ws + WS_H); bf16* Ob = (bf16*)(a->ws + WS_H + SZ_ACT);
     const bf16* Kb = (const bf16*)(a->ws + WS_KB); const bf16* Vt = (const bf16*)(a->ws + WS_VT);
     const float* sinks = a->in[I_SINKS] + j * 16;
     const int fr = lane & 15, fq = lane >> 4;
-    for (int unit = bid; unit < 512; unit += G) {
-        const int b = unit >> 8, kvh = (unit >> 6) & 3, qblk = unit & 63, t0 = qblk * 128;
+    for (int unit = bid; unit < 256; unit += G) {
+        const int b = unit >> 7, kvh = (unit >> 5) & 3, qb2 = unit & 31, t0 = qb2 * 256, tw = t0 - 128;
+        const int head = kvh * 4 + (wave >> 1); const float sink = sinks[head] * 1.4426950408889634f;
+        const size_t grow0 = (size_t)b * SEQ + t0 + (wave & 1) * 128 + fr;
+        const bf16* qp = Qb + grow0 * D + head * 64 + fq * 8;
+        bf16x8 nq0 = *(const bf16x8*)qp, nq1 = *(const bf16x8*)(qp + 32);
         __syncthreads();
-        for (int c = tid; c < 272 * 8; c += NTHREADS) { const int row = c >> 3, ch = c & 7, t = t0 - 128 + row;
-            u32x4 v = (u32x4){0u, 0u, 0u, 0u}; if (row < 256 && t >= 0) v = *(const u32x4*)(Kb + ((size_t)b * SEQ + t) * 256 + kvh * 64 + ch * 8);
+        for (int c = tid; c < KWIN * 8; c += NTHREADS) { const int row = c >> 3, ch = c & 7, t = tw + row;
+            u32x4 v = (u32x4){0u, 0u, 0u, 0u}; if (row < 384 && t >= 0) v = *(const u32x4*)(Kb + ((size_t)b * SEQ + t) * 256 + kvh * 64 + ch * 8);
             *(LAS u32x4*)(lds + row * KROW + ch * 16) = v; }
-        for (int c = tid; c < 64 * 34; c += NTHREADS) { const int d = c / 34, ch = c % 34, t = t0 - 128 + ch * 8;
-            u32x4 v = (u32x4){0u, 0u, 0u, 0u}; if (ch < 32 && t >= 0) v = *(const u32x4*)(Vt + ((size_t)(b * 4 + kvh) * 64 + d) * SEQ + t);
+        for (int c = tid; c < 64 * 50; c += NTHREADS) { const int d = c / 50, ch = c % 50, t = tw + ch * 8;
+            u32x4 v = (u32x4){0u, 0u, 0u, 0u}; if (ch < 48 && t >= 0) v = *(const u32x4*)(Vt + ((size_t)(b * 4 + kvh) * 64 + d) * SEQ + t);
             *(LAS u32x4*)(lds + VT_OFF + d * VROW + ch * 16) = v; }
         __syncthreads();
-        const int head = kvh * 4 + (wave >> 1); const float sink = sinks[head];
-        for (int qt = 0; qt < 4; ++qt) {
-            const int q0 = (wave & 1) * 64 + qt * 16, cb = q0 >> 4;
-            const size_t grow = (size_t)b * SEQ + t0 + q0 + fr;
-            const bf16x8 qf0 = *(const bf16x8*)(Qb + grow * D + head * 64 + fq * 8), qf1 = *(const bf16x8*)(Qb + grow * D + head * 64 + 32 + fq * 8);
+        for (int qt = 0; qt < 8; ++qt) {
+            const int q0 = (wave & 1) * 128 + qt * 16, cb = q0 >> 4;
+            const bf16x8 qf0 = nq0, qf1 = nq1;
+            if (qt < 7) { nq0 = *(const bf16x8*)(qp + (size_t)(qt + 1) * 16 * D); nq1 = *(const bf16x8*)(qp + (size_t)(qt + 1) * 16 * D + 32); }
             f32x4 s[10];
 #pragma unroll
-            for (int c = 0; c < 10; ++c) {
+            for (int c = 0; c < 9; ++c) {
                 const LAS unsigned char* kp = lds + (16 * (cb + c) + fr) * KROW + fq * 16;
                 f32x4 acc = (f32x4){0.f, 0.f, 0.f, 0.f};
                 acc = __builtin_amdgcn_mfma_f32_16x16x32_bf16(*(const LAS bf16x8*)kp, qf0, acc, 0, 0, 0);
                 acc = __builtin_amdgcn_mfma_f32_16x16x32_bf16(*(const LAS bf16x8*)(kp + 64), qf1, acc, 0, 0, 0);
                 s[c] = acc;
             }
-            const int qi = q0 + fr; float mx = -INFINITY;
-#pragma unroll
-            for (int c = 0; c < 10; ++c)
-#pragma unroll
-                for (int i = 0; i < 4; ++i) { const int kj = 16 * (cb + c) + 4 * fq + i; const bool ok = (kj >= qi + 1) && (kj <= qi + 128) && (qblk > 0 || kj >= 128);
-                    s[c][i] = ok ? s[c][i] : -INFINITY; mx = fmaxf(mx, s[c][i]); }
+            float mx = -INFINITY;
+#pragma unroll
+            for (int i = 0; i < 4; ++i) { s[0][i] = (4 * fq + i >= fr + 1) ? s[0][i] : -INFINITY; s[8][i] = (4 * fq + i <= fr) ? s[8][i] : -INFINITY; }
+#pragma unroll
+            for (int c = 0; c < 9; ++c) { const bool dead = (qb2 == 0) && (cb + c < 8);
+#pragma unroll
+                for (int i = 0; i < 4; ++i) { s[c][i] = dead ? -INFINITY : s[c][i]; mx = fmaxf(mx, s[c][i]); } }
             mx = fmaxf(mx, __shfl_xor(mx, 16)); mx = fmaxf(mx, __shfl_xor(mx, 32)); mx = fmaxf(mx, sink);
             float sum = 0.f;
 #pragma unroll
-            for (int c = 0; c < 10; ++c)
-#pragma unroll
-                for (int i = 0; i < 4; ++i) { const float p = __expf(s[c][i] - mx); s[c][i] = p; sum += p; }
+            for (int c = 0; c < 9; ++c)
+#pragma unroll
+                for (int i = 0; i < 4; ++i) { const float p = __builtin_amdgcn_exp2f(s[c][i] - mx); s[c][i] = p; sum += p; }
+            s[9] = (f32x4){0.f, 0.f, 0.f, 0.f};
             sum += __shfl_xor(sum, 16); sum += __shfl_xor(sum, 32);
-            const float inv = 1.0f / (sum + __expf(sink - mx));
+            const float inv = 1.0f / (sum + __builtin_amdgcn_exp2f(sink - mx));
             bf16x8 pb[5];
 #pragma unroll
             for (int pp = 0; pp < 5; ++pp) { u32x4 w; w.x = pk2(s[2 * pp][0], s[2 * pp][1]); w.y = pk2(s[2 * pp][2], s[2 * pp][3]); w.z = pk2(s[2 * pp + 1][0], s[2 * pp + 1][1]); w.w = pk2(s[2 * pp + 1][2], s[2 * pp + 1][3]);
                 pb[pp] = __builtin_bit_cast(bf16x8, w); }
+            bf16* op = Ob + (grow0 + (size_t)qt * 16) * D + head * 64 + 4 * fq;
 #pragma unroll
             for (int dt = 0; dt < 4; ++dt) {
                 f32x4 o = (f32x4){0.f, 0.f, 0.f, 0.f};
@@ -521,36 +539,44 @@
                     o = __builtin_amdgcn_mfma_f32_16x16x32_bf16(__builtin_bit_cast(bf16x8, av), pb[pp], o, 0, 0, 0);
                 }
                 o = o * inv; u32x2 w; w.x = pk2(o[0], o[1]); w.y = pk2(o[2], o[3]);
-                *(u32x2*)(Ob + grow * D + head * 64 + 16 * dt + 4 * fq) = w;
+                *(u32x2*)(op + 16 * dt) = w;
             }
         }
     }
     __syncthreads();
     LAS float* wq = (LAS float*)(lds + SMP_OFF + wave * 1024); LAS float* wsc = wq + 64;
     for (int task = bid * NWAVES + wave; task < NSMP * 16; task += G * NWAVES) {
-        const int b = task >> 4, h = task & 15, kvh = h >> 2; const float sink = sinks[h];
+        const int b = task >> 4, h = task & 15, kvh = h >> 2; const float sink = sinks[h] * 1.4426950408889634f;
         const size_t qoff = (size_t)(MP + b) * D + h * 64;
         wq[lane] = bf2f(Qb[qoff + lane]);
         LDS_WAIT();
         const int sub = lane >> 4, dq = lane & 15;
         const f32x4 q4 = *(const LAS f32x4*)(wq + 4 * dq);
-        const float* ks = a->out + O_KS + (size_t)b * 128 * 256 + kvh * 64; const float* vs = a->out + O_VS + (size_t)b * 128 * 256 + kvh * 64;
-        for (int it = 0; it < 32; ++it) { const int key = it * 4 + sub; const f32x4 k4 = *(const f32x4*)(ks + (size_t)key * 256 + 4 * dq);
+        const float* ks = a->out + O_KS + (size_t)b * 128 * 256 + kvh * 64 + (size_t)sub * 256 + 4 * dq; const float* vs = a->out + O_VS + (size_t)b * 128 * 256 + kvh * 64 + (size_t)sub * 256 + 4 * dq;
+        f32x4 kv[32];
+#pragma unroll
+        for (int it = 0; it < 32; ++it) kv[it] = *(const f32x4*)(ks + (size_t)it * 1024);
+#pragma unroll
+        for (int it = 0; it < 32; ++it) { const f32x4 k4 = kv[it];
             float p = (q4[0] * k4[0] + q4[1] * k4[1]) + (q4[2] * k4[2] + q4[3] * k4[3]);
             p += __shfl_xor(p, 1); p += __shfl_xor(p, 2); p += __shfl_xor(p, 4); p += __shfl_xor(p, 8);
-            if (dq == 0) wsc[key] = p; }
+            if (dq == 0) wsc[it * 4 + sub] = p; }
+#pragma unroll
+        for (int it = 0; it < 32; ++it) kv[it] = *(const f32x4*)(vs + (size_t)it * 1024);
         LDS_WAIT();
         const float s0 = wsc[lane], s1 = wsc[lane + 64];
         const float mx = fmaxf(wave_max(fmaxf(s0, s1)), sink);
-        const float p0 = __expf(s0 - mx), p1 = __expf(s1 - mx);
-        const float inv = 1.0f / (wave_sum(p0 + p1) + __expf(sink - mx));
+        const float p0 = __builtin_amdgcn_exp2f(s0 - mx), p1 = __builtin_amdgcn_exp2f(s1 - mx);
+        const float inv = 1.0f / (wave_sum(p0 + p1) + __builtin_amdgcn_exp2f(sink - mx));
         LDS_WAIT();
         wsc[lane] = p0; wsc[lane + 64] = p1;
         LDS_WAIT();
-        float o = 0.f;
-#pragma unroll 8
-        for (int key = 0; key < 128; ++key) o += wsc[key] * vs[(size_t)key * 256 + lane];
-        Ob[qoff + lane] = (bf16)f2bf(o * inv);
+        f32x4 o4 = (f32x4){0.f, 0.f, 0.f, 0.f};
+#pragma unroll
+        for (int it = 0; it < 32; ++it) o4 = o4 + kv[it] * wsc[it * 4 + sub];
+#pragma unroll
+        for (int e = 0; e < 4; ++e) { o4[e] += __shfl_xor(o4[e], 16); o4[e] += __shfl_xor(o4[e], 32); }
+        if (sub == 0) { u32x2 w; w.x = pk2(o4[0] * inv, o4[1] * inv); w.y = pk2(o4[2] * inv, o4[3] * inv); *(u32x2*)(Ob + qoff + 4 * dq) = w; }
         LDS_WAIT();
     }
 }
@@ -682,7 +708,7 @@
 #pragma unroll
                         for (int w = 0; w < 8; ++w) sacc += part[(w * 16 + bj * 8 + n * 4 + e) * 64 + lane];
                         v[bj][n][e] = sacc; }
-            E.row(MP + 16 * rg + fr, v, pn, wc, fr, fq);
+            E.row(MP + 16 * rg + fr, v, pn, wc, fr, fq, E.ssq_ptr() ? E.ssq_ptr()[MP + 16 * rg + fr] : 0.f);
         }
         __syncthreads();
     }
```

Result: no change. 3.514 ms (-0.4%).
